# Kernel optimization log

Hardware: AMD Instinct MI355X
Metric: run time of the kernel (lower is better)

Reference implementation:

```python
"""One inference step of a hybrid autoregressive decoder trunk (DEPTH layers) for two request groups sharing the same weights.

Per layer:
  h = adaLN(RMSNorm(x), c)
  P = h @ w_in  (single combined input projection; columns split into RWKV-7 columns, pooling columns, branch-gate columns)
  branch A: RWKV-7 time mixing (token shift, data-dependent decay, vector-valued delta-rule state update, per-head group norm, bonus, output gate)
  branch B: causal multi-scale pooling (windows 2/4/8/16 on four channel groups, cumulative-sum form, minus the token, per-group linear map, per-channel scale)
  merge: sigmoid(gate_A) * (A @ w_br_rwkv) + sigmoid(gate_B) * (B @ w_br_pool), then @ w_out; residual add with adaLN gate
  channel mixer: adaLN(RMSNorm(x)) -> squared-ReLU MLP (4*D_MODEL), residual add with adaLN gate
Final RMSNorm.

Inputs:
  x_prompt (BATCH, SEQ, D_MODEL), x_sample (DEC_BATCH, DEC_SEQ, D_MODEL)
  state_shift (DEPTH, DEC_BATCH, RWKV_COLS): last projected RWKV-7 row (token-shift buffer)
  state_pool  (DEPTH, DEC_BATCH, POOL_BUF, POOL_WIDTH): last 15 pooling-input rows
  state_wkv   (DEPTH, DEC_BATCH, N_HEADS, HEAD_SIZE, HEAD_SIZE): RWKV-7 matrix state [value, key]
  c_prompt (BATCH, D_MODEL), c_sample (DEC_BATCH, D_MODEL): conditioning vectors
  followed by the weights.
Output tuple:
  (y_prompt (BATCH, SEQ, D_MODEL), y_sample (DEC_BATCH, DEC_SEQ, D_MODEL),
   new_shift_prompt (DEPTH, BATCH, RWKV_COLS), new_pool_prompt (DEPTH, BATCH, POOL_BUF, POOL_WIDTH),
   new_wkv_prompt (DEPTH, BATCH, N_HEADS, HEAD_SIZE, HEAD_SIZE),
   new_shift_sample (DEPTH, DEC_BATCH, RWKV_COLS), new_pool_sample (DEPTH, DEC_BATCH, POOL_BUF, POOL_WIDTH),
   new_wkv_sample (DEPTH, DEC_BATCH, N_HEADS, HEAD_SIZE, HEAD_SIZE))
"""
import jax, jax.numpy as jnp
from jax import lax

D_MODEL = 1024
BATCH = 8
SEQ = 2048
DEPTH = 4
DEC_BATCH = 128
DEC_SEQ = 8
PAST_LEN = 16384

MIX_WIDTH = D_MODEL // 2
HEAD_SIZE = 64
N_HEADS = MIX_WIDTH // HEAD_SIZE
D_DECAY_LORA = 64
D_AAA_LORA = 64
D_MV_LORA = 32
D_GATE_LORA = 128
POOL_WIDTH = D_MODEL // 2
POOL_WINDOWS = (2, 4, 8, 16)
N_POOL_GROUPS = len(POOL_WINDOWS)
POOL_GROUP = POOL_WIDTH // N_POOL_GROUPS
POOL_BUF = max(POOL_WINDOWS) - 1
D_FF = 4 * D_MODEL
N_BRANCHES = 2
RWKV_COLS = 3 * MIX_WIDTH + D_DECAY_LORA + D_AAA_LORA + D_GATE_LORA
IN_COLS = RWKV_COLS + POOL_WIDTH + N_BRANCHES * D_MODEL
RWKV_SPLITS = (MIX_WIDTH, 2 * MIX_WIDTH, 3 * MIX_WIDTH,
               3 * MIX_WIDTH + D_DECAY_LORA, 3 * MIX_WIDTH + D_DECAY_LORA + D_AAA_LORA)
NORM_EPS = 1e-6
GN_EPS = 64e-5


V_NAMES = ("v0", "v1", "v2")


def rms_norm(x, g):
    xf = x.astype(jnp.float32)
    y = xf * lax.rsqrt(jnp.mean(xf * xf, axis=-1, keepdims=True) + NORM_EPS)
    return (y * g.astype(jnp.float32)).astype(x.dtype)


def ada_mod(c, w, b):
    m = jax.nn.silu(c) @ w + b
    shift, scale, gate = jnp.split(m, 3, axis=-1)
    return shift[:, None], scale[:, None], gate[:, None]


def wkv7_scan(state0, r, decay, k, v, kk, a):
    def step(S, inp):
        r_t, w_t, k_t, v_t, kk_t, a_t = inp
        sa = jnp.einsum("bhvk,bhk->bhv", S, -kk_t)
        S = (S * w_t[:, :, None, :]
             + sa[..., None] * (kk_t * a_t)[:, :, None, :]
             + v_t[..., None] * k_t[:, :, None, :])
        y = jnp.einsum("bhvk,bhk->bhv", S, r_t)
        return S, y
    xs = tuple(jnp.moveaxis(t, 1, 0) for t in (r, decay, k, v, kk, a))
    S, ys = lax.scan(step, state0, xs)
    return jnp.moveaxis(ys, 0, 1), S


def rwkv7_branch(pr, shift_prev, wkv_prev, v_first, lp):
    B, T, _ = pr.shape
    f32 = jnp.float32
    pr_prev = jnp.concatenate([shift_prev[:, None, :].astype(pr.dtype), pr[:, :-1]], axis=1)
    xl = pr + (pr_prev - pr) * lp["mu_shift"]
    r, k, v, xw, xa, xg = jnp.split(xl, RWKV_SPLITS, axis=-1)
    w_logit = (lp["w0"] + jnp.tanh(xw) @ lp["w2"]).astype(f32)
    decay = jnp.exp(-jnp.exp(-jax.nn.softplus(-w_logit) - 0.5))
    a = jax.nn.sigmoid(lp["a0"] + xa @ lp["a2"])
    g = jax.nn.sigmoid(xg) @ lp["g2"]
    if v_first is None:
        v_first = v
    else:
        v = v + (v_first - v) * jax.nn.sigmoid(lp["v0"] + (v @ lp["v1"]) @ lp["v2"])
    heads = lambda t: t.reshape(B, T, N_HEADS, HEAD_SIZE).astype(f32)
    kk = heads(k * lp["k_k"])
    kk = kk * lax.rsqrt(jnp.sum(kk * kk, axis=-1, keepdims=True) + 1e-12)
    k = k * (1 + (a - 1) * lp["k_a"])
    rh, kh, vh, ah = heads(r), heads(k), heads(v), heads(a)
    y, wkv_new = wkv7_scan(wkv_prev.astype(f32), rh, heads(decay), kh, vh, kk, ah)
    mean = jnp.mean(y, axis=-1, keepdims=True)
    var = jnp.mean(jnp.square(y - mean), axis=-1, keepdims=True)
    y = ((y - mean) * lax.rsqrt(var + GN_EPS)).reshape(B, T, MIX_WIDTH)
    y = y * lp["ln_w"].astype(f32) + lp["ln_b"].astype(f32)
    bonus = jnp.sum(rh * kh * lp["r_k"].astype(f32), axis=-1, keepdims=True) * vh
    y = (y + bonus.reshape(B, T, MIX_WIDTH)).astype(pr.dtype) * g
    return y, pr[:, -1], wkv_new, v_first


def pool_branch(pp, pool_prev, pos0, lp):
    B, T, _ = pp.shape
    buf = jnp.concatenate([pool_prev.astype(pp.dtype), pp], axis=1)
    cs = jnp.pad(jnp.cumsum(buf.astype(jnp.float32), axis=1), ((0, 0), (1, 0), (0, 0)))
    pos = pos0 + jnp.arange(T, dtype=jnp.int32)
    hi = cs[:, POOL_BUF + 1:]
    means = []
    for gi, win in enumerate(POOL_WINDOWS):
        ch = slice(gi * POOL_GROUP, (gi + 1) * POOL_GROUP)
        lo = cs[:, POOL_BUF + 1 - win: POOL_BUF + 1 - win + T, ch]
        cnt = jnp.minimum(pos + 1, win).astype(jnp.float32)[None, :, None]
        means.append((hi[..., ch] - lo) / cnt)
    pooled = jnp.concatenate(means, axis=-1).astype(pp.dtype) - pp
    z = jnp.einsum("btgc,gcd->btgd", pooled.reshape(B, T, N_POOL_GROUPS, POOL_GROUP), lp["pool_w"])
    return z.reshape(B, T, POOL_WIDTH) * lp["pool_scale"], buf[:, -POOL_BUF:]


def trunk(x, c, shift0, pool0, wkv0, pos0, W):
    shifts, pools, wkvs = [], [], []
    v_first = None
    for l in range(DEPTH):
        lp = {name: arr[l] for name, arr in W.items() if name not in V_NAMES}
        if l > 0:
            lp.update({name: W[name][l - 1] for name in V_NAMES})
        sh, sc, gt = ada_mod(c, lp["w_ada_mix"], lp["b_ada_mix"])
        h = rms_norm(x, lp["norm_mix"]) * (1 + sc) + sh
        P = h @ lp["w_in"]
        pr, pp, pg = jnp.split(P, [RWKV_COLS, RWKV_COLS + POOL_WIDTH], axis=-1)
        o_r, s_shift, s_wkv, v_first = rwkv7_branch(pr, shift0[l], wkv0[l], v_first, lp)
        o_p, s_pool = pool_branch(pp, pool0[l], pos0, lp)
        g_r, g_p = jnp.split(jax.nn.sigmoid(pg), 2, axis=-1)
        merged = g_r * (o_r @ lp["w_br_rwkv"]) + g_p * (o_p @ lp["w_br_pool"])
        x = x + gt * (merged @ lp["w_out"])
        sh, sc, gt = ada_mod(c, lp["w_ada_mlp"], lp["b_ada_mlp"])
        h = rms_norm(x, lp["norm_mlp"]) * (1 + sc) + sh
        x = x + gt * (jnp.square(jax.nn.relu(h @ lp["w_ff1"])) @ lp["w_ff2"])
        shifts.append(s_shift)
        pools.append(s_pool)
        wkvs.append(s_wkv)
    y = rms_norm(x, W["norm_final"])
    return y, jnp.stack(shifts), jnp.stack(pools), jnp.stack(wkvs)


def setup_inputs(seed: int = 0) -> dict:
    key = jax.random.key(seed)
    ks = iter(jax.random.split(key, 48))
    nrm = lambda shape, s: jax.random.normal(next(ks), shape, jnp.float32) * s
    uni = lambda shape, lo, hi: jax.random.uniform(next(ks), shape, jnp.float32, lo, hi)
    L, D, M = DEPTH, D_MODEL, MIX_WIDTH
    return {
        "x_prompt": nrm((BATCH, SEQ, D), 1.0),
        "x_sample": nrm((DEC_BATCH, DEC_SEQ, D), 1.0),
        "state_shift": nrm((L, DEC_BATCH, RWKV_COLS), 1.0),
        "state_pool": nrm((L, DEC_BATCH, POOL_BUF, POOL_WIDTH), 1.0),
        "state_wkv": nrm((L, DEC_BATCH, N_HEADS, HEAD_SIZE, HEAD_SIZE), 0.3),
        "c_prompt": nrm((BATCH, D), 1.0),
        "c_sample": nrm((DEC_BATCH, D), 1.0),
        "w_ada_mix": nrm((L, D, 3 * D), 0.5 * D ** -0.5),
        "b_ada_mix": nrm((L, 3 * D), 0.02),
        "norm_mix": 1.0 + nrm((L, D), 0.1),
        "w_in": nrm((L, D, IN_COLS), D ** -0.5),
        "mu_shift": uni((L, RWKV_COLS), 0.0, 1.0),
        "w0": uni((L, M), -6.0, 0.0),
        "w2": nrm((L, D_DECAY_LORA, M), 0.1),
        "a0": nrm((L, M), 0.1),
        "a2": nrm((L, D_AAA_LORA, M), D_AAA_LORA ** -0.5),
        "g2": nrm((L, D_GATE_LORA, M), D_GATE_LORA ** -0.5),
        "v0": nrm((L - 1, M), 0.1),
        "v1": nrm((L - 1, M, D_MV_LORA), M ** -0.5),
        "v2": nrm((L - 1, D_MV_LORA, M), D_MV_LORA ** -0.5),
        "k_k": 0.85 + nrm((L, M), 0.05),
        "k_a": 1.0 + nrm((L, M), 0.1),
        "r_k": nrm((L, N_HEADS, HEAD_SIZE), 0.1),
        "ln_w": 1.0 + nrm((L, M), 0.1),
        "ln_b": nrm((L, M), 0.01),
        "pool_w": nrm((L, N_POOL_GROUPS, POOL_GROUP, POOL_GROUP), POOL_GROUP ** -0.5),
        "pool_scale": 1.0 + nrm((L, POOL_WIDTH), 0.1),
        "w_br_rwkv": nrm((L, M, D), M ** -0.5),
        "w_br_pool": nrm((L, POOL_WIDTH, D), POOL_WIDTH ** -0.5),
        "w_out": nrm((L, D, D), D ** -0.5),
        "w_ada_mlp": nrm((L, D, 3 * D), 0.5 * D ** -0.5),
        "b_ada_mlp": nrm((L, 3 * D), 0.02),
        "norm_mlp": 1.0 + nrm((L, D), 0.1),
        "w_ff1": nrm((L, D, D_FF), D ** -0.5),
        "w_ff2": nrm((L, D_FF, D), D_FF ** -0.5),
        "norm_final": 1.0 + nrm((D,), 0.1),
    }


def reference(x_prompt, x_sample, state_shift, state_pool, state_wkv, c_prompt, c_sample,
              w_ada_mix, b_ada_mix, norm_mix, w_in, mu_shift, w0, w2, a0, a2, g2, v0, v1, v2,
              k_k, k_a, r_k, ln_w, ln_b, pool_w, pool_scale, w_br_rwkv, w_br_pool, w_out,
              w_ada_mlp, b_ada_mlp, norm_mlp, w_ff1, w_ff2, norm_final):
    W = {
        "w_ada_mix": w_ada_mix, "b_ada_mix": b_ada_mix, "norm_mix": norm_mix, "w_in": w_in,
        "mu_shift": mu_shift, "w0": w0, "w2": w2, "a0": a0, "a2": a2, "g2": g2,
        "v0": v0, "v1": v1, "v2": v2, "k_k": k_k, "k_a": k_a, "r_k": r_k,
        "ln_w": ln_w, "ln_b": ln_b, "pool_w": pool_w, "pool_scale": pool_scale,
        "w_br_rwkv": w_br_rwkv, "w_br_pool": w_br_pool, "w_out": w_out,
        "w_ada_mlp": w_ada_mlp, "b_ada_mlp": b_ada_mlp, "norm_mlp": norm_mlp,
        "w_ff1": w_ff1, "w_ff2": w_ff2, "norm_final": norm_final,
    }
    Bp = x_prompt.shape[0]
    shift0 = jnp.zeros((DEPTH, Bp, RWKV_COLS), x_prompt.dtype)
    pool0 = jnp.zeros((DEPTH, Bp, POOL_BUF, POOL_WIDTH), x_prompt.dtype)
    wkv0 = jnp.zeros((DEPTH, Bp, N_HEADS, HEAD_SIZE, HEAD_SIZE), jnp.float32)
    y_prompt, shift_p, pool_p, wkv_p = trunk(x_prompt, c_prompt, shift0, pool0, wkv0, 0, W)
    y_sample, shift_s, pool_s, wkv_s = trunk(x_sample, c_sample, state_shift, state_pool,
                                             state_wkv, PAST_LEN, W)
    return (y_prompt, y_sample, shift_p, pool_p, wkv_p, shift_s, pool_s, wkv_s)
```

## Files before the change

kernel.hip:

```cpp
#include <hip/hip_runtime.h>
#include <cstdio>
#include <cstdint>

#ifndef PROBE_DUP
#define PROBE_DUP -1
#endif
#define DUPN(k) ((PROBE_DUP == (k)) ? 2 : 1)
#ifndef MK_ONE_LAUNCH
#define MK_ONE_LAUNCH 1
#endif

#define GAS __attribute__((address_space(1)))
#define LAS __attribute__((address_space(3)))
typedef unsigned short bf16;
typedef unsigned v4u __attribute__((ext_vector_type(4)));
typedef unsigned v2u __attribute__((ext_vector_type(2)));
typedef float f32x4 __attribute__((ext_vector_type(4)));
typedef float f32x2 __attribute__((ext_vector_type(2)));
typedef short bf16x8 __attribute__((ext_vector_type(8)));

constexpr int D = 1024, DEPTH = 4, NSEQ_P = 8, T_P = 2048, NSEQ_S = 128, T_S = 8;
constexpr int MP = NSEQ_P * T_P, MS = NSEQ_S * T_S, M = MP + MS;
constexpr int NSEQ = NSEQ_P + NSEQ_S;
constexpr int MIX = 512, HS = 64, NH = 8, POOLW = 512, PGRP = 128, PBUF = 15, DFF = 4096;
constexpr int RWKV_COLS = 1792, IN_COLS = 4352;
constexpr int C_R = 0, C_K = 512, C_V = 1024, C_XW = 1536, C_XA = 1600, C_XG = 1664, C_PP = 1792, C_GR = 2304, C_GP = 3328;
constexpr int MODW = 8 * 3072;
constexpr int NWAVES = 8, NTHR = 512;

enum { I_XP = 0, I_XS, I_SSHIFT, I_SPOOL, I_SWKV, I_CP, I_CS, I_WADAMIX, I_BADAMIX, I_NORMMIX, I_WIN, I_MU, I_W0, I_W2, I_A0, I_A2, I_G2,
       I_V0, I_V1, I_V2, I_KK, I_KA, I_RK, I_LNW, I_LNB, I_POOLW, I_POOLS, I_WBRR, I_WBRP, I_WOUT, I_WADAMLP, I_BADAMLP, I_NORMMLP, I_WFF1, I_WFF2, I_NORMF, N_IN };
constexpr size_t O_Y = 0, O_SHP = (size_t)M * D, O_POP = O_SHP + 4 * 8 * 1792, O_WKP = O_POP + 4 * 8 * 15 * 512, O_SHS = O_WKP + 4 * 8 * 8 * 4096,
                 O_POS = O_SHS + 4 * 128 * 1792, O_WKS = O_POS + (size_t)4 * 128 * 15 * 512, O_END = O_WKS + (size_t)4 * 128 * 8 * 4096;

constexpr size_t MiB = 1u << 20;
constexpr size_t WS_CTL = 0, CTL_ZERO_BYTES = 1 * MiB;
constexpr size_t WS_MOD = 1 * MiB;
constexpr size_t WS_SC = 14 * MiB;
constexpr size_t WS_WIN = 16 * MiB;
constexpr size_t WS_WBR = 25 * MiB;
constexpr size_t WS_WOUT = 27 * MiB;
constexpr size_t WS_WFF1 = 29 * MiB;
constexpr size_t WS_WFF2 = 37 * MiB;
constexpr size_t WS_WSM = 45 * MiB;
constexpr size_t SM_W2 = 0, SM_A2 = 65536, SM_G2 = 131072, SM_V1 = 262144, SM_V2 = 294912, SM_PW = 327680;
constexpr size_t WS_H = 48 * MiB;
constexpr size_t WS_P = 82 * MiB;
constexpr size_t WS_R = 227 * MiB, WS_K2 = 244 * MiB, WS_V = 261 * MiB, WS_KK = 278 * MiB, WS_B = 295 * MiB;
constexpr size_t WS_W = 312 * MiB;
constexpr size_t WS_ORP = 346 * MiB;
constexpr size_t WS_G = 380 * MiB;
constexpr size_t WS_VF = 397 * MiB;
constexpr size_t WS_Y = 414 * MiB;
constexpr size_t WS_END = 448 * MiB;

constexpr int CW_BAR = 4096;

constexpr int RING_BYTES = 131072, LDSCTL_OFF = RING_BYTES, MISC_OFF = LDSCTL_OFF + 320, LDS_BYTES = 147456;

typedef __bf16 bf16x2_t __attribute__((ext_vector_type(2)));
__device__ __forceinline__ unsigned cvt_pk_bf16(float lo, float hi) { f32x2 v = {lo, hi}; bf16x2_t b = __builtin_convertvector(v, bf16x2_t); return __builtin_bit_cast(unsigned, b); }
__device__ __forceinline__ float bf_lo(unsigned u) { return __builtin_bit_cast(float, u << 16); }
__device__ __forceinline__ float bf_hi(unsigned u) { return __builtin_bit_cast(float, u & 0xffff0000u); }
__device__ __forceinline__ float sigmoidf_(float x) { return 1.0f / (1.0f + __expf(-x)); }
__device__ __forceinline__ float tanhf_(float x) { return 1.0f - 2.0f / (1.0f + __expf(2.0f * x)); }
__device__ __forceinline__ float wave_sum(float v) {
#pragma unroll
    for (int o = 1; o < 64; o <<= 1) v += __shfl_xor(v, o);
    return v;
}
__device__ __forceinline__ int launder_tid() { int t = threadIdx.x; asm volatile("" : "+v"(t)); return t; }
template <int CTRL> __device__ __forceinline__ float dpp_f(float x) { return __builtin_bit_cast(float, __builtin_amdgcn_update_dpp(0, __builtin_bit_cast(int, x), CTRL, 0xF, 0xF, true)); }
__device__ __forceinline__ float row16_sum(float x) { x += dpp_f<0xB1>(x); x += dpp_f<0x4E>(x); x += dpp_f<0x141>(x); x += dpp_f<0x140>(x); return x; }
#define LDS_WAIT() asm volatile("s_waitcnt lgkmcnt(0)" ::: "memory")
#define VM_WAIT() asm volatile("s_waitcnt vmcnt(0)" ::: "memory")

namespace pg8 {
#define PG8_LAS __attribute__((address_space(3)))
typedef unsigned short bf16_t;
constexpr int BM = 256, BK = 64, HALF = 128, HTB = HALF * BK * 2, STAGE_BYTES = 8 * HTB, NXCD = 8, WGM = 8;

__host__ __device__ __forceinline__ int lds_byte(int r, int c) { const int st = (r >> 4) * 2 + (c >> 5), rr = r & 15, cc = c & 31, ob = rr * 64 + cc * 2; return st * 1024 + (ob ^ (((ob >> 9) & 1) << 5)); }
__host__ __device__ __forceinline__ void stage_rc(int b, int& R, int& C) { const int st = b / 1024, sb = b % 1024, swz = sb ^ (((sb >> 9) & 1) << 5); R = (st >> 1) * 16 + swz / 64; C = (st & 1) * 32 + (swz % 64) / 2; }
__host__ __device__ __forceinline__ int perm32(int rho) { const int n = rho >> 4, i = rho & 15; return 8 * (i >> 2) + 4 * n + (i & 3); }

struct Unit { int pm, pn; };
struct Gemm { const bf16_t* A; const bf16_t* Bt; int M, N, K; };

struct StaticOrder {
    int nM, nN, nwg, G, c;
    __host__ __device__ void init(int M_, int N_, int G_, int c_) { nM = M_ / BM; nN = N_ / BM; nwg = nM * nN; G = G_; c = c_; }
    __host__ __device__ bool next(int i, Unit& u) const {
        const long L = (long)i * G + c; if (L >= nwg) return false;
        int wgid = (int)L; { const int q = nwg / NXCD, r = nwg % NXCD, xcd = wgid % NXCD, off = wgid / NXCD; wgid = (xcd < r ? xcd * (q + 1) : r * (q + 1) + (xcd - r) * q) + off; }
        const int nig = WGM * nN, gid = wgid / nig, fm = gid * WGM, gsz = (nM - fm) < WGM ? (nM - fm) : WGM;
        u.pm = fm + ((wgid % nig) % gsz); u.pn = (wgid % nig) / gsz; return true;
    }
};

template <class Epi, class Sched, bool ALIGN_EPI = false, bool SP2 = false>
__device__ __forceinline__ void gemm_phase(PG8_LAS unsigned char* lds, const Gemm g, const Sched& S, const Epi& E) {
    const int tid = launder_tid(), wid = __builtin_amdgcn_readfirstlane(tid >> 6), lane = tid & 63, wr = wid >> 2, wc = wid & 3, fr = lane & 15, fq = lane >> 4;
    const int K = g.K, nt = K / BK;
    unsigned voffA[2], voffB[2];
#pragma unroll
    for (int i = 0; i < 2; ++i) { int R, C; stage_rc(tid * 16 + i * 8192, R, C); const int Rb = (R & ~31) + perm32(R & 31);
        voffA[i] = (unsigned)(R * K + C) * 2u; voffB[i] = (unsigned)(Rb * K + C) * 2u; }
    const size_t kstep = (size_t)(BK * 2);
    const size_t hstep = (size_t)HALF * K * 2;
    const size_t tstep = 2 * hstep;
    const unsigned ldsw = (unsigned)wid * 1024u;
    const int aoff = lds_byte(wr * 64 + fr, fq * 8), boff = lds_byte(wc * 32 + fr, fq * 8);
#define PG8_SA(b, h) (((b) * 2 + (h)) * HTB)
#define PG8_SB(b, h) ((4 + (b) * 2 + (h)) * HTB)
#define PG8_STAGE(bufoff, gbase, voff) do { _Pragma("unroll") for (int _i = 0; _i < 2; ++_i) \
        __builtin_amdgcn_global_load_lds((const unsigned*)((const char*)(gbase) + (voff)[_i]), (PG8_LAS unsigned*)(lds + (bufoff) + ldsw + _i * 8192), 16, 0, 0); } while (0)
#define PG8_LDA(dst, b, h) do { _Pragma("unroll") for (int m = 0; m < 4; ++m) _Pragma("unroll") for (int k = 0; k < 2; ++k) dst[m][k] = *(const PG8_LAS bf16x8*)(lds + PG8_SA(b, h) + aoff + m * 2048 + k * 1024); } while (0)
#define PG8_LDB(dst, b, h) do { _Pragma("unroll") for (int n = 0; n < 2; ++n) _Pragma("unroll") for (int k = 0; k < 2; ++k) dst[n][k] = *(const PG8_LAS bf16x8*)(lds + PG8_SB(b, h) + boff + n * 2048 + k * 1024); } while (0)
#define PG8_MMA(ai, bj, At, Bt) do { __builtin_amdgcn_s_setprio(1); _Pragma("unroll") for (int m = 0; m < 4; ++m) _Pragma("unroll") for (int n = 0; n < 2; ++n) _Pragma("unroll") for (int k = 0; k < 2; ++k) \
        acc[ai][bj][m][n] = __builtin_amdgcn_mfma_f32_16x16x32_bf16(Bt[n][k], At[m][k], acc[ai][bj][m][n], 0, 0, 0); __builtin_amdgcn_s_setprio(0); } while (0)
#define PG8_WAIT_V(n) asm volatile("s_waitcnt vmcnt(" #n ")" ::: "memory")
#define PG8_WAIT_L(n) asm volatile("s_waitcnt lgkmcnt(" #n ")" ::: "memory")
#define PG8_BAR __builtin_amdgcn_s_barrier()
#define PG8_SCHED __builtin_amdgcn_sched_barrier(0)
    Unit cur, nxt; int ui = 0;
    if (!S.next(0, cur)) return;
    f32x4 acc[2][2][4][2];
#pragma unroll
    for (int a = 0; a < 2; ++a)
#pragma unroll
        for (int b = 0; b < 2; ++b)
#pragma unroll
            for (int m = 0; m < 4; ++m)
#pragma unroll
                for (int n = 0; n < 2; ++n) acc[a][b][m][n] = (f32x4){0.f, 0.f, 0.f, 0.f};
    bf16x8 At[4][2], B0[2][2], B1[2][2];
    const char* cA = (const char*)g.A + (size_t)cur.pm * tstep; const char* cB = (const char*)g.Bt + (size_t)cur.pn * tstep;
    if constexpr (SP2) {
        PG8_STAGE(PG8_SB(0, 0), cB, voffB); PG8_STAGE(PG8_SB(0, 1), cB + hstep, voffB); PG8_STAGE(PG8_SA(0, 0), cA, voffA); PG8_STAGE(PG8_SA(0, 1), cA + hstep, voffA);
        if (wr == 1) PG8_BAR;
        PG8_WAIT_V(2); PG8_BAR;
        PG8_STAGE(PG8_SB(1, 0), cB + kstep, voffB); PG8_STAGE(PG8_SA(1, 0), cA + kstep, voffA); PG8_STAGE(PG8_SB(1, 1), cB + hstep + kstep, voffB);
        PG8_WAIT_V(6); PG8_BAR;
    } else {
        PG8_STAGE(PG8_SB(0, 0), cB, voffB); PG8_STAGE(PG8_SA(0, 0), cA, voffA); PG8_STAGE(PG8_SB(0, 1), cB + hstep, voffB); PG8_STAGE(PG8_SA(0, 1), cA + hstep, voffA);
        if (wr == 1) PG8_BAR;
        PG8_WAIT_V(4); PG8_BAR;
        PG8_STAGE(PG8_SB(1, 0), cB + kstep, voffB); PG8_STAGE(PG8_SA(1, 0), cA + kstep, voffA); PG8_STAGE(PG8_SB(1, 1), cB + hstep + kstep, voffB);
        PG8_WAIT_V(6); PG8_BAR;
    }
    for (;;) {
        const bool has_next = S.next(ui + 1, nxt);
        const char* nA = has_next ? (const char*)g.A + (size_t)nxt.pm * tstep : cA; const char* nB = has_next ? (const char*)g.Bt + (size_t)nxt.pn * tstep : cB;
        for (int t = 0; t < nt; t += 2) {
            const bool last = (t == nt - 2);
            const char* a1 = cA + (size_t)(t + 1) * kstep;
            const char* a2 = last ? nA : cA + (size_t)(t + 2) * kstep; const char* b2 = last ? nB : cB + (size_t)(t + 2) * kstep;
            const char* a3 = a2 + kstep; const char* b3 = b2 + kstep;
            if constexpr (Epi::HOOK) { if (t == E.hook_t) E.hook(acc, cur, wr, wc, fr, fq); }
            if constexpr (SP2) {
            PG8_LDB(B0, 0, 0); PG8_LDB(B1, 0, 1); PG8_SCHED; PG8_LDA(At, 0, 0); PG8_STAGE(PG8_SA(1, 1), a1 + hstep, voffA);
            PG8_WAIT_V(8); PG8_WAIT_L(0); PG8_BAR; PG8_MMA(0, 0, At, B0); PG8_MMA(0, 1, At, B1); PG8_BAR; PG8_SCHED;
            PG8_LDA(At, 0, 1); PG8_STAGE(PG8_SB(0, 0), b2, voffB); PG8_STAGE(PG8_SB(0, 1), b2 + hstep, voffB); PG8_STAGE(PG8_SA(0, 0), a2, voffA);
            PG8_WAIT_V(8); PG8_WAIT_L(0); PG8_BAR; PG8_MMA(1, 0, At, B0); PG8_MMA(1, 1, At, B1); PG8_BAR; PG8_SCHED;
            PG8_LDB(B0, 1, 0); PG8_LDB(B1, 1, 1); PG8_SCHED; PG8_LDA(At, 1, 0); PG8_STAGE(PG8_SA(0, 1), a2 + hstep, voffA);
            PG8_WAIT_V(8); PG8_WAIT_L(0); PG8_BAR; PG8_MMA(0, 0, At, B0); PG8_MMA(0, 1, At, B1); PG8_BAR; PG8_SCHED;
            PG8_LDA(At, 1, 1); PG8_STAGE(PG8_SB(1, 0), b3, voffB); PG8_STAGE(PG8_SB(1, 1), b3 + hstep, voffB); PG8_STAGE(PG8_SA(1, 0), a3, voffA);
            PG8_WAIT_V(8); PG8_WAIT_L(0); PG8_BAR; PG8_MMA(1, 0, At, B0); PG8_MMA(1, 1, At, B1); PG8_BAR; PG8_SCHED;
            } else {
            PG8_LDB(B0, 0, 0); PG8_SCHED; PG8_LDA(At, 0, 0); PG8_STAGE(PG8_SA(1, 1), a1 + hstep, voffA);
            PG8_WAIT_L(8); PG8_BAR; PG8_WAIT_L(0); PG8_MMA(0, 0, At, B0); PG8_BAR; PG8_SCHED;
            PG8_LDB(B1, 0, 1); PG8_STAGE(PG8_SB(0, 0), b2, voffB);
            PG8_BAR; PG8_WAIT_L(0); PG8_MMA(0, 1, At, B1); PG8_BAR;
            PG8_LDA(At, 0, 1); PG8_STAGE(PG8_SA(0, 0), a2, voffA);
            PG8_BAR; PG8_WAIT_L(0); PG8_MMA(1, 0, At, B0); PG8_BAR; PG8_SCHED;
            PG8_STAGE(PG8_SB(0, 1), b2 + hstep, voffB);
            PG8_WAIT_V(6); PG8_BAR; PG8_MMA(1, 1, At, B1); PG8_BAR;
            PG8_LDB(B0, 1, 0); PG8_SCHED; PG8_LDA(At, 1, 0); PG8_STAGE(PG8_SA(0, 1), a2 + hstep, voffA);
            PG8_WAIT_L(8); PG8_BAR; PG8_WAIT_L(0); PG8_MMA(0, 0, At, B0); PG8_BAR; PG8_SCHED;
            PG8_LDB(B1, 1, 1); PG8_STAGE(PG8_SB(1, 0), b3, voffB);
            PG8_BAR; PG8_WAIT_L(0); PG8_MMA(0, 1, At, B1); PG8_BAR;
            PG8_LDA(At, 1, 1); PG8_STAGE(PG8_SA(1, 0), a3, voffA);
            PG8_BAR; PG8_WAIT_L(0); PG8_MMA(1, 0, At, B0); PG8_BAR; PG8_SCHED;
            PG8_STAGE(PG8_SB(1, 1), b3 + hstep, voffB);
            PG8_WAIT_V(6); PG8_BAR; PG8_MMA(1, 1, At, B1); PG8_BAR;
            }
        }
        if constexpr (ALIGN_EPI) { if (wr == 0) PG8_BAR; }
        E(acc, cur, wr, wc, fr, fq);
        if (!has_next) break;
#pragma unroll
        for (int a = 0; a < 2; ++a)
#pragma unroll
            for (int b = 0; b < 2; ++b)
#pragma unroll
                for (int m = 0; m < 4; ++m)
#pragma unroll
                    for (int n = 0; n < 2; ++n) acc[a][b][m][n] = (f32x4){0.f, 0.f, 0.f, 0.f};
        cur = nxt; cA = nA; cB = nB; ++ui;
        if constexpr (ALIGN_EPI) { if (wr == 1) PG8_BAR; }
    }
    PG8_WAIT_V(0);
    if constexpr (!ALIGN_EPI) { if (wr == 0) PG8_BAR; }
    PG8_BAR;
#undef PG8_SA
#undef PG8_SB
#undef PG8_STAGE
#undef PG8_LDA
#undef PG8_LDB
#undef PG8_MMA
#undef PG8_WAIT_V
#undef PG8_WAIT_L
#undef PG8_BAR
#undef PG8_SCHED
}
}

__device__ __forceinline__ int row_seq(int m) { return m < MP ? (m >> 11) : NSEQ_P + ((m - MP) >> 3); }
__device__ __forceinline__ int row_t(int m) { return m < MP ? (m & (T_P - 1)) : ((m - MP) & (T_S - 1)); }

struct EpiBase { static constexpr bool HOOK = false; int hook_t; };

struct EpiStoreBf16 {
    static constexpr bool HOOK = false; int hook_t;
    bf16* O; int ldc; int act;
    __device__ __forceinline__ void hook_apply(int, int, f32x4&, f32x4&) const {}
    __device__ __forceinline__ void apply(int row, int col, f32x4 v0, f32x4 v1) const {
        if (act == 1) {
#pragma unroll
            for (int j = 0; j < 4; ++j) { float a = fmaxf(v0[j], 0.f), b = fmaxf(v1[j], 0.f); v0[j] = a * a; v1[j] = b * b; } }
        v4u w; w.x = cvt_pk_bf16(v0[0], v0[1]); w.y = cvt_pk_bf16(v0[2], v0[3]); w.z = cvt_pk_bf16(v1[0], v1[1]); w.w = cvt_pk_bf16(v1[2], v1[3]);
        *(v4u*)(O + (size_t)row * ldc + col) = w;
    }
    __device__ __forceinline__ void hook(f32x4 (&)[2][2][4][2], const pg8::Unit&, int, int, int, int) const {}
    __device__ __forceinline__ void operator()(const f32x4 (&acc)[2][2][4][2], const pg8::Unit& u, int wr, int wc, int fr, int fq) const {
        asm volatile("" : "+v"(fr), "+v"(fq));
        const int row0 = u.pm * 256 + wr * 64 + fr, col0 = u.pn * 256 + wc * 32 + 8 * fq;
#pragma unroll
        for (int ai = 0; ai < 2; ++ai)
#pragma unroll
            for (int m = 0; m < 4; ++m) { bf16* rowp = O + (size_t)(row0 + ai * 128 + m * 16) * ldc + col0;
#pragma unroll
                for (int bj = 0; bj < 2; ++bj) { f32x4 v0 = acc[ai][bj][m][0], v1 = acc[ai][bj][m][1];
                    if (act == 1) {
#pragma unroll
                        for (int j = 0; j < 4; ++j) { float a = fmaxf(v0[j], 0.f), b = fmaxf(v1[j], 0.f); v0[j] = a * a; v1[j] = b * b; } }
                    v4u w; w.x = cvt_pk_bf16(v0[0], v0[1]); w.y = cvt_pk_bf16(v0[2], v0[3]); w.z = cvt_pk_bf16(v1[0], v1[1]); w.w = cvt_pk_bf16(v1[2], v1[3]);
                    *(v4u*)(rowp + bj * 128) = w; } }
    }
};

struct EpiMod {
    static constexpr bool HOOK = false; int hook_t;
    float* O; const float* bmix; const float* bmlp;
    __device__ __forceinline__ void hook(f32x4 (&)[2][2][4][2], const pg8::Unit&, int, int, int, int) const {}
    __device__ __forceinline__ void operator()(const f32x4 (&acc)[2][2][4][2], const pg8::Unit& u, int wr, int wc, int fr, int fq) const {
        asm volatile("" : "+v"(fr), "+v"(fq));
        const int row0 = u.pm * 256 + wr * 64 + fr, col0 = u.pn * 256 + wc * 32 + 8 * fq;
        const int mat = (u.pn * 256) / 3072, l = mat >> 1, which = mat & 1;
        const float* bias = (which ? bmlp : bmix) + l * 3072 - mat * 3072;
#pragma unroll
        for (int ai = 0; ai < 2; ++ai)
#pragma unroll
            for (int m = 0; m < 4; ++m) { const int row = row0 + ai * 128 + m * 16; if (row >= NSEQ) continue;
#pragma unroll
                for (int bj = 0; bj < 2; ++bj) { const int col = col0 + bj * 128;
                    const f32x4 b0 = *(const f32x4*)(bias + col), b1 = *(const f32x4*)(bias + col + 4);
                    *(f32x4*)(O + (size_t)row * MODW + col) = acc[ai][bj][m][0] + b0; *(f32x4*)(O + (size_t)row * MODW + col + 4) = acc[ai][bj][m][1] + b1; } }
    }
};

struct EpiRes {
    static constexpr bool HOOK = false; int hook_t;
    float* X; const float* gate;
    __device__ __forceinline__ void hook_apply(int, int, f32x4&, f32x4&) const {}
    __device__ __forceinline__ void apply(int row, int col, f32x4 v0, f32x4 v1) const {
        const float* gr = gate + (size_t)row_seq(row) * MODW + col; float* xr = X + (size_t)row * D + col;
        const f32x4 g0 = *(const f32x4*)gr, g1 = *(const f32x4*)(gr + 4);
        f32x4 x0 = *(const f32x4*)xr, x1 = *(const f32x4*)(xr + 4);
        x0 += g0 * v0; x1 += g1 * v1;
        *(f32x4*)xr = x0; *(f32x4*)(xr + 4) = x1;
    }
    __device__ __forceinline__ void hook(f32x4 (&)[2][2][4][2], const pg8::Unit&, int, int, int, int) const {}
    __device__ __forceinline__ void operator()(const f32x4 (&acc)[2][2][4][2], const pg8::Unit& u, int wr, int wc, int fr, int fq) const {
        asm volatile("" : "+v"(fr), "+v"(fq));
        const int row0 = u.pm * 256 + wr * 64 + fr, col0 = u.pn * 256 + wc * 32 + 8 * fq;
#pragma unroll
        for (int ai = 0; ai < 2; ++ai)
#pragma unroll
            for (int m = 0; m < 4; ++m) { const int row = row0 + ai * 128 + m * 16; const float* gr = gate + (size_t)row_seq(row) * MODW; float* xr = X + (size_t)row * D;
#pragma unroll
                for (int bj = 0; bj < 2; ++bj) { const int col = col0 + bj * 128;
                    const f32x4 g0 = *(const f32x4*)(gr + col), g1 = *(const f32x4*)(gr + col + 4);
                    f32x4 x0 = *(const f32x4*)(xr + col), x1 = *(const f32x4*)(xr + col + 4);
                    x0 += g0 * acc[ai][bj][m][0]; x1 += g1 * acc[ai][bj][m][1];
                    *(f32x4*)(xr + col) = x0; *(f32x4*)(xr + col + 4) = x1; } }
    }
};

struct EpiMerge {
    static constexpr bool HOOK = true; int hook_t;
    const bf16* P; bf16* O;
    __device__ __forceinline__ void hook_apply(int row, int col, f32x4& v0, f32x4& v1) const {
        const bf16* pr = P + (size_t)row * IN_COLS + col; const v4u a = *(const v4u*)(pr + C_GR), b = *(const v4u*)(pr + C_GP);
        const float ga[8] = {bf_lo(a.x), bf_hi(a.x), bf_lo(a.y), bf_hi(a.y), bf_lo(a.z), bf_hi(a.z), bf_lo(a.w), bf_hi(a.w)};
        const float gb[8] = {bf_lo(b.x), bf_hi(b.x), bf_lo(b.y), bf_hi(b.y), bf_lo(b.z), bf_hi(b.z), bf_lo(b.w), bf_hi(b.w)};
#pragma unroll
        for (int j = 0; j < 4; ++j) { v0[j] *= (1.0f + __expf(-gb[j])) / (1.0f + __expf(-ga[j])); v1[j] *= (1.0f + __expf(-gb[4 + j])) / (1.0f + __expf(-ga[4 + j])); }
    }
    __device__ __forceinline__ void apply(int row, int col, f32x4 v0, f32x4 v1) const {
        const v4u b = *(const v4u*)(P + (size_t)row * IN_COLS + C_GP + col);
        const float gb[8] = {bf_lo(b.x), bf_hi(b.x), bf_lo(b.y), bf_hi(b.y), bf_lo(b.z), bf_hi(b.z), bf_lo(b.w), bf_hi(b.w)};
#pragma unroll
        for (int j = 0; j < 4; ++j) { v0[j] *= sigmoidf_(gb[j]); v1[j] *= sigmoidf_(gb[4 + j]); }
        v4u w; w.x = cvt_pk_bf16(v0[0], v0[1]); w.y = cvt_pk_bf16(v0[2], v0[3]); w.z = cvt_pk_bf16(v1[0], v1[1]); w.w = cvt_pk_bf16(v1[2], v1[3]);
        *(v4u*)(O + (size_t)row * D + col) = w;
    }
    __device__ __forceinline__ void hook(f32x4 (&acc)[2][2][4][2], const pg8::Unit& u, int wr, int wc, int fr, int fq) const {
        asm volatile("" : "+v"(fr), "+v"(fq));
        const int row0 = u.pm * 256 + wr * 64 + fr, col0 = u.pn * 256 + wc * 32 + 8 * fq;
#pragma unroll
        for (int ai = 0; ai < 2; ++ai)
#pragma unroll
            for (int m = 0; m < 4; ++m) { const bf16* pr = P + (size_t)(row0 + ai * 128 + m * 16) * IN_COLS + col0;
#pragma unroll
                for (int bj = 0; bj < 2; ++bj) { const v4u a = *(const v4u*)(pr + C_GR + bj * 128), b = *(const v4u*)(pr + C_GP + bj * 128);
                    float ga[8] = {bf_lo(a.x), bf_hi(a.x), bf_lo(a.y), bf_hi(a.y), bf_lo(a.z), bf_hi(a.z), bf_lo(a.w), bf_hi(a.w)};
                    float gb[8] = {bf_lo(b.x), bf_hi(b.x), bf_lo(b.y), bf_hi(b.y), bf_lo(b.z), bf_hi(b.z), bf_lo(b.w), bf_hi(b.w)};
#pragma unroll
                    for (int j = 0; j < 4; ++j) { acc[ai][bj][m][0][j] *= (1.0f + __expf(-gb[j])) / (1.0f + __expf(-ga[j]));
                                                  acc[ai][bj][m][1][j] *= (1.0f + __expf(-gb[4 + j])) / (1.0f + __expf(-ga[4 + j])); } } }
    }
    __device__ __forceinline__ void operator()(const f32x4 (&acc)[2][2][4][2], const pg8::Unit& u, int wr, int wc, int fr, int fq) const {
        asm volatile("" : "+v"(fr), "+v"(fq));
        const int row0 = u.pm * 256 + wr * 64 + fr, col0 = u.pn * 256 + wc * 32 + 8 * fq;
#pragma unroll
        for (int ai = 0; ai < 2; ++ai)
#pragma unroll
            for (int m = 0; m < 4; ++m) { const size_t row = (size_t)(row0 + ai * 128 + m * 16); const bf16* pr = P + row * IN_COLS + col0;
#pragma unroll
                for (int bj = 0; bj < 2; ++bj) { const v4u b = *(const v4u*)(pr + C_GP + bj * 128);
                    float gb[8] = {bf_lo(b.x), bf_hi(b.x), bf_lo(b.y), bf_hi(b.y), bf_lo(b.z), bf_hi(b.z), bf_lo(b.w), bf_hi(b.w)};
                    f32x4 v0 = acc[ai][bj][m][0], v1 = acc[ai][bj][m][1];
#pragma unroll
                    for (int j = 0; j < 4; ++j) { v0[j] *= sigmoidf_(gb[j]); v1[j] *= sigmoidf_(gb[4 + j]); }
                    v4u w; w.x = cvt_pk_bf16(v0[0], v0[1]); w.y = cvt_pk_bf16(v0[2], v0[3]); w.z = cvt_pk_bf16(v1[0], v1[1]); w.w = cvt_pk_bf16(v1[2], v1[3]);
                    *(v4u*)(O + row * D + col0 + bj * 128) = w; } }
    }
};

#define MFMA16(a, b, c) __builtin_amdgcn_mfma_f32_16x16x32_bf16((a), (b), (c), 0, 0, 0)
template <class Epi>
__device__ __forceinline__ void sgemm_tiles(LAS unsigned char* lds, const bf16* A, const bf16* Bt, int N, int K, const Epi& E, int t0, int tstep, int tend) {
    const int tid = launder_tid(), wid = __builtin_amdgcn_readfirstlane(tid >> 6), lane = tid & 63, fr = lane & 15, fq = lane >> 4, wm = wid & 3, wn = wid >> 2;
    int R, C; pg8::stage_rc(tid * 16, R, C);
    const int Rb = (R & ~31) + pg8::perm32(R & 31);
    const unsigned ldsw = (unsigned)wid * 1024u;
    const int aoff = pg8::lds_byte(wm * 16 + fr, fq * 8), boff = 8192 + pg8::lds_byte(wn * 32 + fr, fq * 8);
    const int nk = K / 64;
#define SG_STAGE(slot, kt) do { __builtin_amdgcn_global_load_lds((const unsigned*)(ag + (size_t)(kt) * 64), (LAS unsigned*)(lds + (slot) * 16384 + ldsw), 16, 0, 0); \
                                __builtin_amdgcn_global_load_lds((const unsigned*)(bg + (size_t)(kt) * 64), (LAS unsigned*)(lds + (slot) * 16384 + 8192 + ldsw), 16, 0, 0); } while (0)
    for (int t = t0; t < tend; t += tstep) {
        const int rt = t & 15, ct = t >> 4, r0 = MP + 64 * rt, c0 = 64 * ct;
        const bf16* ag = A + (size_t)(r0 + R) * K + C; const bf16* bg = Bt + (size_t)(c0 + Rb) * K + C;
        f32x4 acc0 = (f32x4){0.f, 0.f, 0.f, 0.f}, acc1 = acc0;
        SG_STAGE(0, 0); SG_STAGE(1, 1); SG_STAGE(2, 2);
        for (int kt = 0; kt < nk; ++kt) {
            if (kt + 2 < nk) asm volatile("s_waitcnt vmcnt(4)" ::: "memory"); else if (kt + 1 < nk) asm volatile("s_waitcnt vmcnt(2)" ::: "memory"); else asm volatile("s_waitcnt vmcnt(0)" ::: "memory");
            __builtin_amdgcn_s_barrier();
            if (kt + 3 < nk) SG_STAGE((kt + 3) & 3, kt + 3);
            if constexpr (Epi::HOOK) { if (kt == E.hook_t) E.hook_apply(r0 + wm * 16 + fr, c0 + wn * 32 + 8 * fq, acc0, acc1); }
            const LAS unsigned char* sl = lds + (kt & 3) * 16384;
            const bf16x8 a0 = *(const LAS bf16x8*)(sl + aoff), a1 = *(const LAS bf16x8*)(sl + aoff + 1024);
            const bf16x8 b00 = *(const LAS bf16x8*)(sl + boff), b01 = *(const LAS bf16x8*)(sl + boff + 1024), b10 = *(const LAS bf16x8*)(sl + boff + 2048), b11 = *(const LAS bf16x8*)(sl + boff + 3072);
            acc0 = MFMA16(b00, a0, acc0); acc1 = MFMA16(b10, a0, acc1);
            acc0 = MFMA16(b01, a1, acc0); acc1 = MFMA16(b11, a1, acc1);
        }
        E.apply(r0 + wm * 16 + fr, c0 + wn * 32 + 8 * fq, acc0, acc1);
        __builtin_amdgcn_s_barrier();
    }
#undef SG_STAGE
}

#define XB_TMO      128
#define XB_XCNT(j)  (256  + 64 * (j))
#define XB_XSUB(j)  (1280 + 64 * (j))
#define XB_XGEN(j)  (2304 + 64 * (j))
#define XB_TOP      3328
#define XB_TOPGEN   3392
#define XCD_BAR_WORDS 3456
#define XB_SPIN_CAP (1u << 22)

__device__ __forceinline__ unsigned xb_ld(unsigned* p)              { return __hip_atomic_load(p, __ATOMIC_RELAXED, __HIP_MEMORY_SCOPE_AGENT); }
__device__ __forceinline__ unsigned xb_add(unsigned* p, unsigned v) { return __hip_atomic_fetch_add(p, v, __ATOMIC_RELAXED, __HIP_MEMORY_SCOPE_AGENT); }
__device__ __forceinline__ unsigned xb_xcc_id() { return (unsigned)__builtin_amdgcn_s_getreg((3 << 11) | 20) & 0xFu; }
#define XB_SPIN(cond, bar) do { unsigned _sp = 0; while (cond) { __builtin_amdgcn_s_sleep(1); \
    if ((++_sp & 255u) == 0u) { if (xb_ld(&(bar)[XB_TMO])) break; if (_sp > XB_SPIN_CAP) { atomicAdd(&(bar)[XB_TMO], 1u); break; } } } } while (0)

struct XcdBarrier { unsigned* bar; unsigned x; volatile LAS unsigned* st; };

__device__ __forceinline__ XcdBarrier xcd_barrier_post(unsigned* bar, volatile LAS unsigned* st) {
    XcdBarrier b; b.bar = bar; b.x = xb_xcc_id(); b.st = st;
    if (threadIdx.x == 0) (void)xb_add(&bar[XB_XCNT(b.x)], 1u);
    return b;
}
__device__ __forceinline__ void xcd_barrier_complete(unsigned* bar, unsigned x, unsigned& nloc, unsigned& nx) {
    const unsigned G = gridDim.x * gridDim.y * gridDim.z;
    unsigned sum, cnt, mine, sp = 0u;
    for (;;) {
        sum = 0u; cnt = 0u; mine = 0u;
#pragma unroll
        for (unsigned j = 0; j < 16; ++j) { const unsigned c = xb_ld(&bar[XB_XCNT(j)]); sum += c; cnt += (c > 0u) ? 1u : 0u; mine = (j == x) ? c : mine; }
        if (sum == G) break;
        __builtin_amdgcn_s_sleep(1);
        if ((++sp & 255u) == 0u) { if (xb_ld(&bar[XB_TMO])) break; if (sp > XB_SPIN_CAP) { atomicAdd(&bar[XB_TMO], 1u); break; } }
    }
    nloc = mine > 0u ? mine : 1u; nx = cnt > 0u ? cnt : 1u;
}
__device__ __forceinline__ void xcd_barrier(const XcdBarrier& b) {
    asm volatile("s_waitcnt vmcnt(0)" ::: "memory");
    __syncthreads();
    if (threadIdx.x == 0) {
        unsigned* bar = b.bar;
        __builtin_amdgcn_s_waitcnt(0);
        unsigned nloc = b.st[0], nx = b.st[1];
        if (nloc == 0u) { xcd_barrier_complete(bar, b.x, nloc, nx); b.st[0] = nloc; b.st[1] = nx; }
        const unsigned old = xb_add(&bar[XB_XSUB(b.x)], 1u);
        const unsigned gen = old / nloc;
        if (old + 1u == (gen + 1u) * nloc) {
            __builtin_amdgcn_fence(__ATOMIC_RELEASE, "agent");
            asm volatile("s_waitcnt vmcnt(0)" ::: "memory");
            const unsigned og = xb_add(&bar[XB_TOP], 1u);
            const unsigned tg = og / nx;
            if (og + 1u == (tg + 1u) * nx) xb_add(&bar[XB_TOPGEN], 1u);
            else XB_SPIN(xb_ld(&bar[XB_TOPGEN]) == tg, bar);
            __builtin_amdgcn_fence(__ATOMIC_ACQUIRE, "agent");
            xb_add(&bar[XB_XGEN(b.x)], 1u);
            asm volatile("s_waitcnt vmcnt(0)" ::: "memory");
        } else {
            XB_SPIN(xb_ld(&bar[XB_XGEN(b.x)]) == gen, bar);
            __builtin_amdgcn_fence(__ATOMIC_ACQUIRE, "agent");
            asm volatile("s_waitcnt vmcnt(0)" ::: "memory");
        }
    }
    __syncthreads();
}

struct Args { const float* in[N_IN]; float* out; unsigned char* ws; int ph_lo, ph_hi; };

__device__ __forceinline__ void transpose_item(const float* W, int N, bf16* WT, int ldt, int item, LAS float* scr, int lane) {
    const int nblk = N / 32, kb = item / nblk, nb = item % nblk, k0 = 64 * kb, n0 = 32 * nb;
#pragma unroll 8
    for (int i = 0; i < 32; ++i) { const int kk = 2 * i + (lane >> 5); scr[kk * 33 + (lane & 31)] = W[(size_t)(k0 + kk) * N + n0 + (lane & 31)]; }
    LDS_WAIT(); asm volatile("" ::: "memory");
    const int c = lane & 7;
#pragma unroll
    for (int j = 0; j < 4; ++j) { const int n = (lane >> 3) + 8 * j; const LAS float* s = scr + (8 * c) * 33 + n;
        v4u o; o.x = cvt_pk_bf16(s[0 * 33], s[1 * 33]); o.y = cvt_pk_bf16(s[2 * 33], s[3 * 33]); o.z = cvt_pk_bf16(s[4 * 33], s[5 * 33]); o.w = cvt_pk_bf16(s[6 * 33], s[7 * 33]);
        *(v4u*)(WT + (size_t)(n0 + n) * ldt + k0 + 8 * c) = o; }
    LDS_WAIT(); asm volatile("" ::: "memory");
}

struct PrepCtx {
    const bf16* P; const float* sshift; const float* spool; const float* mu;
};
__device__ __forceinline__ void load_xl8(const PrepCtx& c, int m, int seq, int t, int col, float (&o)[8]) {
    const v4u cu = *(const v4u*)(c.P + (size_t)m * IN_COLS + col);
    float cur[8] = {bf_lo(cu.x), bf_hi(cu.x), bf_lo(cu.y), bf_hi(cu.y), bf_lo(cu.z), bf_hi(cu.z), bf_lo(cu.w), bf_hi(cu.w)};
    float pv[8];
    if (t > 0) { const v4u pu = *(const v4u*)(c.P + (size_t)(m - 1) * IN_COLS + col);
        pv[0] = bf_lo(pu.x); pv[1] = bf_hi(pu.x); pv[2] = bf_lo(pu.y); pv[3] = bf_hi(pu.y); pv[4] = bf_lo(pu.z); pv[5] = bf_hi(pu.z); pv[6] = bf_lo(pu.w); pv[7] = bf_hi(pu.w); }
    else if (seq >= NSEQ_P) { const float* s = c.sshift + (size_t)(seq - NSEQ_P) * RWKV_COLS + col; const f32x4 a = *(const f32x4*)s, b = *(const f32x4*)(s + 4);
        pv[0] = a[0]; pv[1] = a[1]; pv[2] = a[2]; pv[3] = a[3]; pv[4] = b[0]; pv[5] = b[1]; pv[6] = b[2]; pv[7] = b[3]; }
    else {
#pragma unroll
        for (int i = 0; i < 8; ++i) pv[i] = 0.f; }
    const f32x4 m0 = *(const f32x4*)(c.mu + col), m1 = *(const f32x4*)(c.mu + col + 4);
#pragma unroll
    for (int i = 0; i < 4; ++i) { o[i] = cur[i] + (pv[i] - cur[i]) * m0[i]; o[4 + i] = cur[4 + i] + (pv[4 + i] - cur[4 + i]) * m1[i]; }
}
__device__ __forceinline__ void load_xl4(const PrepCtx& c, int m, int seq, int t, int col, float (&o)[4]) {
    const v2u cu = *(const v2u*)(c.P + (size_t)m * IN_COLS + col);
    float cur[4] = {bf_lo(cu.x), bf_hi(cu.x), bf_lo(cu.y), bf_hi(cu.y)};
    float pv[4];
    if (t > 0) { const v2u pu = *(const v2u*)(c.P + (size_t)(m - 1) * IN_COLS + col); pv[0] = bf_lo(pu.x); pv[1] = bf_hi(pu.x); pv[2] = bf_lo(pu.y); pv[3] = bf_hi(pu.y); }
    else if (seq >= NSEQ_P) { const f32x4 a = *(const f32x4*)(c.sshift + (size_t)(seq - NSEQ_P) * RWKV_COLS + col); pv[0] = a[0]; pv[1] = a[1]; pv[2] = a[2]; pv[3] = a[3]; }
    else { pv[0] = pv[1] = pv[2] = pv[3] = 0.f; }
    const f32x4 m0 = *(const f32x4*)(c.mu + col);
#pragma unroll
    for (int i = 0; i < 4; ++i) o[i] = cur[i] + (pv[i] - cur[i]) * m0[i];
}
__device__ __forceinline__ bf16x8 pack8(const float (&f)[8]) {
    v4u u; u.x = cvt_pk_bf16(f[0], f[1]); u.y = cvt_pk_bf16(f[2], f[3]); u.z = cvt_pk_bf16(f[4], f[5]); u.w = cvt_pk_bf16(f[6], f[7]);
    return __builtin_bit_cast(bf16x8, u);
}
__device__ __forceinline__ v2u pack4(float a, float b, float c, float d) { v2u u; u.x = cvt_pk_bf16(a, b); u.y = cvt_pk_bf16(c, d); return u; }

__global__ void __launch_bounds__(NTHR, 2) mk_fwd(Args args) {
    extern __shared__ __attribute__((aligned(16))) unsigned char lds_raw[];
    LAS unsigned char* lds = (LAS unsigned char*)lds_raw;
    const int G = gridDim.x, NGW = G * NWAVES;
#define PH_IDS() const int tid = launder_tid(), lane = tid & 63, wave = __builtin_amdgcn_readfirstlane(tid >> 6), gw = blockIdx.x * NWAVES + wave; LAS float* scr = (LAS float*)(lds + wave * 16384); (void)lane; (void)gw; (void)scr
    unsigned char* ws = args.ws;
    float* out = args.out;
    unsigned* ctl = (unsigned*)(ws + WS_CTL);
    volatile LAS unsigned* MISC = (volatile LAS unsigned*)(lds + MISC_OFF);
    for (int u = threadIdx.x; u < (LDS_BYTES - LDSCTL_OFF) / 4; u += NTHR) ((LAS unsigned*)(lds + LDSCTL_OFF))[u] = 0u;
    __syncthreads();
    const int lo = args.ph_lo, hi = args.ph_hi;
    XcdBarrier bar; bar.bar = ctl + CW_BAR; bar.x = 0; bar.st = nullptr;
    if (hi - lo > 1) bar = xcd_barrier_post(ctl + CW_BAR, MISC + 8);
#define IN(k) (lo <= (k) && (k) < hi)
#define SEAM(k) do { if (IN(k) && IN((k) + 1)) xcd_barrier(bar); } while (0)
#define SAMPLE_TILES(Abuf, Btp, N_, K_, E_, nbig) do { const int nt_ = 16 * ((N_) / 64), rem_ = (nbig) % G; int first_ = 0, cnt_ = G; if (rem_ > 0 && rem_ <= G / 2) { first_ = rem_; cnt_ = G - rem_; } \
        if ((int)blockIdx.x >= first_) sgemm_tiles(lds, Abuf, Btp, N_, K_, E_, (int)blockIdx.x - first_, cnt_, nt_); } while (0)

    float* X = out + O_Y;
    float* MOD = (float*)(ws + WS_MOD);
    bf16* SC = (bf16*)(ws + WS_SC);
    bf16* H = (bf16*)(ws + WS_H);
    bf16* P = (bf16*)(ws + WS_P);
    bf16* Rb = (bf16*)(ws + WS_R); bf16* K2b = (bf16*)(ws + WS_K2); bf16* Vb = (bf16*)(ws + WS_V); bf16* KKb = (bf16*)(ws + WS_KK); bf16* Bb = (bf16*)(ws + WS_B);
    float* Wd = (float*)(ws + WS_W);
    bf16* ORP = (bf16*)(ws + WS_ORP); bf16* Gb = (bf16*)(ws + WS_G); bf16* VF = (bf16*)(ws + WS_VF);
    float* Y = (float*)(ws + WS_Y);
    bf16* WIN_T = (bf16*)(ws + WS_WIN); bf16* WBR_T = (bf16*)(ws + WS_WBR); bf16* WOUT_T = (bf16*)(ws + WS_WOUT); bf16* WFF1_T = (bf16*)(ws + WS_WFF1); bf16* WFF2_T = (bf16*)(ws + WS_WFF2);
    bf16* W2T = (bf16*)(ws + WS_WSM + SM_W2); bf16* A2T = (bf16*)(ws + WS_WSM + SM_A2); bf16* G2T = (bf16*)(ws + WS_WSM + SM_G2);
    bf16* V1T = (bf16*)(ws + WS_WSM + SM_V1); bf16* V2T = (bf16*)(ws + WS_WSM + SM_V2); bf16* PWT = (bf16*)(ws + WS_WSM + SM_PW);
    bf16* ADA_T = P;

    int ph = 0;
    if (IN(ph)) for (int rep_ = 0; rep_ < DUPN(10); ++rep_) { PH_IDS();
        constexpr int I_ADA = (D / 64) * (3072 / 32);
        for (int it = gw; it < 8 * I_ADA; it += NGW) { const int mat = it / I_ADA, r = it % I_ADA, l = mat >> 1, which = mat & 1;
            const float* W = (which ? args.in[I_WADAMLP] : args.in[I_WADAMIX]) + (size_t)l * D * 3072;
            transpose_item(W, 3072, ADA_T + (size_t)mat * 3072 * D, D, r, scr, lane); }
        for (int r = gw; r < 256; r += NGW) {
            const float* c = r < NSEQ_P ? args.in[I_CP] + (size_t)r * D : args.in[I_CS] + (size_t)(r - NSEQ_P) * D;
#pragma unroll
            for (int j = 0; j < 4; ++j) { f32x4 v = (f32x4){0.f, 0.f, 0.f, 0.f}; if (r < NSEQ) v = *(const f32x4*)(c + 4 * lane + 256 * j);
#pragma unroll
                for (int i = 0; i < 4; ++i) v[i] = v[i] * sigmoidf_(v[i]);
                *(v2u*)(SC + (size_t)r * D + 4 * lane + 256 * j) = pack4(v[0], v[1], v[2], v[3]); } }
        for (int m = gw; m < M; m += NGW) {
            const float* src = m < MP ? args.in[I_XP] + (size_t)m * D : args.in[I_XS] + (size_t)(m - MP) * D;
#pragma unroll
            for (int j = 0; j < 4; ++j) *(f32x4*)(X + (size_t)m * D + 4 * lane + 256 * j) = *(const f32x4*)(src + 4 * lane + 256 * j); }
    }
    SEAM(ph); ++ph;
    if (IN(ph)) for (int rep_ = 0; rep_ < DUPN(11); ++rep_) {
        pg8::Gemm g{SC, ADA_T, 256, MODW, D}; pg8::StaticOrder S; S.init(256, MODW, G, (int)blockIdx.x);
        EpiMod E{0, MOD, args.in[I_BADAMIX], args.in[I_BADAMLP]};
        pg8::gemm_phase<EpiMod, pg8::StaticOrder, true, true>(lds, g, S, E);
    }
    SEAM(ph); ++ph;

    for (int l = 0; l < DEPTH; ++l) {
        const float* modmix = MOD + (size_t)(2 * l) * 3072;
        const float* modmlp = MOD + (size_t)(2 * l + 1) * 3072;
        if (IN(ph)) for (int rep_ = 0; rep_ < DUPN(0); ++rep_) { PH_IDS();
            constexpr int N_IN_ = (D / 64) * (IN_COLS / 32), N_BR = (MIX / 64) * (D / 32), N_OUT = (D / 64) * (D / 32), N_F1 = (D / 64) * (DFF / 32), N_F2 = (DFF / 64) * (D / 32);
            constexpr int N_W2 = 1 * 16, N_G2 = 2 * 16, N_V1 = 8 * 1, N_PW = 4 * (2 * 4);
            constexpr int TOT = N_IN_ + 2 * N_BR + N_OUT + N_F1 + N_F2 + 2 * N_W2 + N_G2 + N_V1 + N_PW;
            for (int it = gw; it < TOT; it += NGW) { int r = it;
                if (r < N_IN_) { transpose_item(args.in[I_WIN] + (size_t)l * D * IN_COLS, IN_COLS, WIN_T, D, r, scr, lane); continue; } r -= N_IN_;
                if (r < N_BR) { transpose_item(args.in[I_WBRR] + (size_t)l * MIX * D, D, WBR_T, D, r, scr, lane); continue; } r -= N_BR;
                if (r < N_BR) { transpose_item(args.in[I_WBRP] + (size_t)l * POOLW * D, D, WBR_T + MIX, D, r, scr, lane); continue; } r -= N_BR;
                if (r < N_OUT) { transpose_item(args.in[I_WOUT] + (size_t)l * D * D, D, WOUT_T, D, r, scr, lane); continue; } r -= N_OUT;
                if (r < N_F1) { transpose_item(args.in[I_WFF1] + (size_t)l * D * DFF, DFF, WFF1_T, D, r, scr, lane); continue; } r -= N_F1;
                if (r < N_F2) { transpose_item(args.in[I_WFF2] + (size_t)l * DFF * D, D, WFF2_T, DFF, r, scr, lane); continue; } r -= N_F2;
                if (r < N_W2) { transpose_item(args.in[I_W2] + (size_t)l * 64 * MIX, MIX, W2T, 64, r, scr, lane); continue; } r -= N_W2;
                if (r < N_W2) { transpose_item(args.in[I_A2] + (size_t)l * 64 * MIX, MIX, A2T, 64, r, scr, lane); continue; } r -= N_W2;
                if (r < N_G2) { transpose_item(args.in[I_G2] + (size_t)l * 128 * MIX, MIX, G2T, 128, r, scr, lane); continue; } r -= N_G2;
                if (r < N_V1) { if (l > 0) transpose_item(args.in[I_V1] + (size_t)(l - 1) * MIX * 32, 32, V1T, MIX, r, scr, lane); continue; } r -= N_V1;
                { const int gi = r / 8; transpose_item(args.in[I_POOLW] + ((size_t)l * 4 + gi) * PGRP * PGRP, PGRP, PWT + (size_t)gi * PGRP * PGRP, PGRP, r % 8, scr, lane); }
            }
            if (l > 0) {
                const float* v2 = args.in[I_V2] + (size_t)(l - 1) * 32 * MIX;
                for (int e = blockIdx.x * NTHR + tid; e < 32 * MIX; e += G * NTHR) { const int n = e >> 5, k = e & 31; V2T[e] = (bf16)(cvt_pk_bf16(v2[(size_t)k * MIX + n], 0.f) & 0xffffu); }
            }
            const float* nw = args.in[I_NORMMIX] + (size_t)l * D;
            for (int m = gw; m < M; m += NGW) {
                const float* xr = X + (size_t)m * D; const float* mo = modmix + (size_t)row_seq(m) * MODW;
                f32x4 v[4]; float s = 0.f;
#pragma unroll
                for (int j = 0; j < 4; ++j) { v[j] = *(const f32x4*)(xr + 4 * lane + 256 * j); s += (v[j][0] * v[j][0] + v[j][1] * v[j][1]) + (v[j][2] * v[j][2] + v[j][3] * v[j][3]); }
                const float rstd = 1.0f / sqrtf(wave_sum(s) * (1.0f / D) + 1e-6f);
#pragma unroll
                for (int j = 0; j < 4; ++j) { const int c = 4 * lane + 256 * j; const f32x4 g = *(const f32x4*)(nw + c), sh = *(const f32x4*)(mo + c), sc = *(const f32x4*)(mo + 1024 + c);
                    f32x4 o;
#pragma unroll
                    for (int i = 0; i < 4; ++i) o[i] = v[j][i] * rstd * g[i] * (1.0f + sc[i]) + sh[i];
                    *(v2u*)(H + (size_t)m * D + c) = pack4(o[0], o[1], o[2], o[3]); }
            }
        }
        SEAM(ph); ++ph;
        if (IN(ph)) for (int rep_ = 0; rep_ < DUPN(1); ++rep_) {
            pg8::Gemm g{H, WIN_T, MP, IN_COLS, D}; pg8::StaticOrder S; S.init(MP, IN_COLS, G, (int)blockIdx.x);
            EpiStoreBf16 E{0, P, IN_COLS, 0};
            pg8::gemm_phase<EpiStoreBf16, pg8::StaticOrder, true, true>(lds, g, S, E);
            SAMPLE_TILES(H, WIN_T, IN_COLS, D, E, (MP / 256) * (IN_COLS / 256));
        }
        SEAM(ph); ++ph;
        if (IN(ph)) for (int rep_ = 0; rep_ < DUPN(2); ++rep_) { PH_IDS();
            PrepCtx pc; pc.P = P; pc.sshift = args.in[I_SSHIFT] + (size_t)l * NSEQ_S * RWKV_COLS; pc.spool = args.in[I_SPOOL] + (size_t)l * NSEQ_S * PBUF * POOLW; pc.mu = args.in[I_MU] + (size_t)l * RWKV_COLS;
            const float* w0 = args.in[I_W0] + (size_t)l * MIX; const float* a0 = args.in[I_A0] + (size_t)l * MIX;
            const float* kkw = args.in[I_KK] + (size_t)l * MIX; const float* kaw = args.in[I_KA] + (size_t)l * MIX;
            const float* v0 = l > 0 ? args.in[I_V0] + (size_t)(l - 1) * MIX : nullptr;
            const float* pscale = args.in[I_POOLS] + (size_t)l * POOLW;
            constexpr int NTILE = M / 16, NTASK = 6 * NTILE + NSEQ;
            for (int task = gw; task < NTASK; task += NGW) {
                int ln_ = lane; asm volatile("" : "+v"(ln_));
                const int tok = ln_ & 15, q = ln_ >> 4;
                if (task >= 6 * NTILE) {
                    const int seq = task - 6 * NTILE;
                    if (seq < NSEQ_P) {
                        const int mlast = seq * T_P + T_P - 1;
                        float* so = out + O_SHP + ((size_t)l * NSEQ_P + seq) * RWKV_COLS;
                        for (int c = lane; c < RWKV_COLS; c += 64) so[c] = bf_lo((unsigned)P[(size_t)mlast * IN_COLS + c]);
                        float* po = out + O_POP + ((size_t)l * NSEQ_P + seq) * PBUF * POOLW;
                        for (int e = lane; e < PBUF * POOLW; e += 64) { const int i = e >> 9, c = e & 511; po[e] = bf_lo((unsigned)P[(size_t)(mlast - 14 + i) * IN_COLS + C_PP + c]); }
                    } else {
                        const int b = seq - NSEQ_P, mfirst = MP + b * T_S;
                        float* so = out + O_SHS + ((size_t)l * NSEQ_S + b) * RWKV_COLS;
                        for (int c = lane; c < RWKV_COLS; c += 64) so[c] = bf_lo((unsigned)P[(size_t)(mfirst + T_S - 1) * IN_COLS + c]);
                        float* po = out + O_POS + ((size_t)l * NSEQ_S + b) * PBUF * POOLW; const float* sp = pc.spool + (size_t)b * PBUF * POOLW;
                        for (int e = lane; e < PBUF * POOLW; e += 64) { const int i = e >> 9, c = e & 511;
                            po[e] = i < 7 ? sp[(size_t)(8 + i) * POOLW + c] : bf_lo((unsigned)P[(size_t)(mfirst + i - 7) * IN_COLS + C_PP + c]); }
                    }
                    continue;
                }
                const int type = task / NTILE, tile = task % NTILE, m = tile * 16 + tok, seq = row_seq(m), t = row_t(m);
                if (type == 0) {
#pragma unroll 2
                    for (int cb = q; cb < 64; cb += 4) { float x[8]; load_xl8(pc, m, seq, t, C_R + 8 * cb, x);
                        *(bf16x8*)(Rb + (size_t)m * MIX + 8 * cb) = pack8(x); }
                    if (l == 0)
#pragma unroll 2
                    for (int cb = q; cb < 64; cb += 4) { float x[8]; load_xl8(pc, m, seq, t, C_V + 8 * cb, x); const bf16x8 pk = pack8(x);
                        *(bf16x8*)(Vb + (size_t)m * MIX + 8 * cb) = pk; *(bf16x8*)(VF + (size_t)m * MIX + 8 * cb) = pk; }
                } else if (type == 1) {
                    bf16x8 af[2];
#pragma unroll
                    for (int ks = 0; ks < 2; ++ks) { float x[8]; load_xl8(pc, m, seq, t, C_XW + 32 * ks + 8 * q, x);
#pragma unroll
                        for (int i = 0; i < 8; ++i) x[i] = tanhf_(x[i]);
                        af[ks] = pack8(x); }
#pragma unroll 2
                    for (int nt = 0; nt < 32; ++nt) { f32x4 acc = (f32x4){0.f, 0.f, 0.f, 0.f};
#pragma unroll
                        for (int ks = 0; ks < 2; ++ks) { const bf16x8 wf = *(const bf16x8*)(W2T + (size_t)(16 * nt + tok) * 64 + 32 * ks + 8 * q); acc = MFMA16(wf, af[ks], acc); }
                        const int c = 16 * nt + 4 * q; const f32x4 w0v = *(const f32x4*)(w0 + c); f32x4 o;
#pragma unroll
                        for (int r = 0; r < 4; ++r) o[r] = __expf(-0.6065306597126334f * sigmoidf_(w0v[r] + acc[r]));
                        *(f32x4*)(Wd + (size_t)m * MIX + c) = o; }
                } else if (type == 2) {
                    bf16x8 af[2];
#pragma unroll
                    for (int ks = 0; ks < 2; ++ks) { float x[8]; load_xl8(pc, m, seq, t, C_XA + 32 * ks + 8 * q, x); af[ks] = pack8(x); }
#pragma unroll 1
                    for (int hh = 0; hh < NH; ++hh) {
                        float kv[4][4], av[4][4], kkv[4][4]; float ss = 0.f;
#pragma unroll
                        for (int n4 = 0; n4 < 4; ++n4) { const int nt = 4 * hh + n4; f32x4 acc = (f32x4){0.f, 0.f, 0.f, 0.f};
#pragma unroll
                            for (int ks = 0; ks < 2; ++ks) { const bf16x8 wf = *(const bf16x8*)(A2T + (size_t)(16 * nt + tok) * 64 + 32 * ks + 8 * q); acc = MFMA16(wf, af[ks], acc); }
                            const int c = 16 * nt + 4 * q; const f32x4 a0v = *(const f32x4*)(a0 + c), kkwv = *(const f32x4*)(kkw + c);
                            load_xl4(pc, m, seq, t, C_K + c, kv[n4]);
#pragma unroll
                            for (int r = 0; r < 4; ++r) { av[n4][r] = sigmoidf_(a0v[r] + acc[r]); kkv[n4][r] = kv[n4][r] * kkwv[r]; ss += kkv[n4][r] * kkv[n4][r]; } }
                        ss += __shfl_xor(ss, 16); ss += __shfl_xor(ss, 32);
                        const float rn = 1.0f / sqrtf(ss + 1e-12f);
#pragma unroll
                        for (int n4 = 0; n4 < 4; ++n4) { const int c = 16 * (4 * hh + n4) + 4 * q; const f32x4 kav = *(const f32x4*)(kaw + c);
                            float k2[4], kn[4], bb[4];
#pragma unroll
                            for (int r = 0; r < 4; ++r) { kn[r] = kkv[n4][r] * rn; k2[r] = kv[n4][r] * (1.0f + (av[n4][r] - 1.0f) * kav[r]); bb[r] = kn[r] * av[n4][r]; }
                            *(v2u*)(K2b + (size_t)m * MIX + c) = pack4(k2[0], k2[1], k2[2], k2[3]);
                            *(v2u*)(KKb + (size_t)m * MIX + c) = pack4(kn[0], kn[1], kn[2], kn[3]);
                            *(v2u*)(Bb + (size_t)m * MIX + c) = pack4(bb[0], bb[1], bb[2], bb[3]); }
                    }
                } else if (type == 3) {
                    bf16x8 af[4];
#pragma unroll
                    for (int ks = 0; ks < 4; ++ks) { float x[8]; load_xl8(pc, m, seq, t, C_XG + 32 * ks + 8 * q, x);
#pragma unroll
                        for (int i = 0; i < 8; ++i) x[i] = sigmoidf_(x[i]);
                        af[ks] = pack8(x); }
#pragma unroll 2
                    for (int nt = 0; nt < 32; ++nt) { f32x4 acc = (f32x4){0.f, 0.f, 0.f, 0.f};
#pragma unroll
                        for (int ks = 0; ks < 4; ++ks) { const bf16x8 wf = *(const bf16x8*)(G2T + (size_t)(16 * nt + tok) * 128 + 32 * ks + 8 * q); acc = MFMA16(wf, af[ks], acc); }
                        *(v2u*)(Gb + (size_t)m * MIX + 16 * nt + 4 * q) = pack4(acc[0], acc[1], acc[2], acc[3]); }
                } else if (type == 4) {
                    if (l > 0) {
                        f32x4 a1[2] = {(f32x4){0.f, 0.f, 0.f, 0.f}, (f32x4){0.f, 0.f, 0.f, 0.f}};
#pragma unroll 2
                        for (int ks = 0; ks < 16; ++ks) { float x[8]; load_xl8(pc, m, seq, t, C_V + 32 * ks + 8 * q, x); const bf16x8 af = pack8(x);
#pragma unroll
                            for (int nt = 0; nt < 2; ++nt) { const bf16x8 wf = *(const bf16x8*)(V1T + (size_t)(16 * nt + tok) * MIX + 32 * ks + 8 * q); a1[nt] = MFMA16(wf, af, a1[nt]); } }
                        float tt[8] = {a1[0][0], a1[0][1], a1[0][2], a1[0][3], a1[1][0], a1[1][1], a1[1][2], a1[1][3]};
                        const bf16x8 tf = pack8(tt);
#pragma unroll 2
                        for (int nt = 0; nt < 32; ++nt) {
                            const v2u wa = *(const v2u*)(V2T + (size_t)(16 * nt + tok) * 32 + 4 * q), wb = *(const v2u*)(V2T + (size_t)(16 * nt + tok) * 32 + 16 + 4 * q);
                            v4u wu; wu.x = wa.x; wu.y = wa.y; wu.z = wb.x; wu.w = wb.y;
                            const f32x4 acc = MFMA16(__builtin_bit_cast(bf16x8, wu), tf, ((f32x4){0.f, 0.f, 0.f, 0.f}));
                            const int c = 16 * nt + 4 * q; float vv[4]; load_xl4(pc, m, seq, t, C_V + c, vv);
                            const f32x4 v0v = *(const f32x4*)(v0 + c); const v2u vfu = *(const v2u*)(VF + (size_t)m * MIX + c);
                            const float vf[4] = {bf_lo(vfu.x), bf_hi(vfu.x), bf_lo(vfu.y), bf_hi(vfu.y)}; float o[4];
#pragma unroll
                            for (int r = 0; r < 4; ++r) o[r] = vv[r] + (vf[r] - vv[r]) * sigmoidf_(v0v[r] + acc[r]);
                            *(v2u*)(Vb + (size_t)m * MIX + c) = pack4(o[0], o[1], o[2], o[3]); }
                    }
                } else {
#pragma unroll 1
                    for (int gi = 0; gi < 4; ++gi) { const int win = 2 << gi; bf16x8 af[4];
#pragma unroll
                        for (int ks = 0; ks < 4; ++ks) { const int c = PGRP * gi + 32 * ks + 8 * q; float sum[8], cur[8];
                            __builtin_amdgcn_sched_barrier(0);
#pragma unroll
                            for (int i = 0; i < 8; ++i) { sum[i] = 0.f; cur[i] = 0.f; }
#pragma unroll 2
                            for (int i = 0; i < win; ++i) { const int tt = t - i; float x[8];
                                if (tt >= 0) { const v4u u = *(const v4u*)(P + (size_t)(m - i) * IN_COLS + C_PP + c);
                                    x[0] = bf_lo(u.x); x[1] = bf_hi(u.x); x[2] = bf_lo(u.y); x[3] = bf_hi(u.y); x[4] = bf_lo(u.z); x[5] = bf_hi(u.z); x[6] = bf_lo(u.w); x[7] = bf_hi(u.w); }
                                else if (seq >= NSEQ_P) { const float* s = pc.spool + ((size_t)(seq - NSEQ_P) * PBUF + (PBUF + tt)) * POOLW + c; const f32x4 a = *(const f32x4*)s, b = *(const f32x4*)(s + 4);
                                    x[0] = a[0]; x[1] = a[1]; x[2] = a[2]; x[3] = a[3]; x[4] = b[0]; x[5] = b[1]; x[6] = b[2]; x[7] = b[3]; }
                                else {
#pragma unroll
                                    for (int j = 0; j < 8; ++j) x[j] = 0.f; }
#pragma unroll
                                for (int j = 0; j < 8; ++j) { sum[j] += x[j]; if (i == 0) cur[j] = x[j]; } }
                            const float inv = 1.0f / (float)((seq < NSEQ_P && t + 1 < win) ? t + 1 : win);
#pragma unroll
                            for (int j = 0; j < 8; ++j) sum[j] = sum[j] * inv - cur[j];
                            af[ks] = pack8(sum); }
#pragma unroll 2
                        for (int nt = 0; nt < 8; ++nt) { f32x4 acc = (f32x4){0.f, 0.f, 0.f, 0.f};
#pragma unroll
                            for (int ks = 0; ks < 4; ++ks) { const bf16x8 wf = *(const bf16x8*)(PWT + ((size_t)gi * PGRP + 16 * nt + tok) * PGRP + 32 * ks + 8 * q); acc = MFMA16(wf, af[ks], acc); }
                            const int d = PGRP * gi + 16 * nt + 4 * q; const f32x4 sc = *(const f32x4*)(pscale + d);
                            *(v2u*)(ORP + (size_t)m * D + MIX + d) = pack4(acc[0] * sc[0], acc[1] * sc[1], acc[2] * sc[2], acc[3] * sc[3]); } }
                }
            }
        }
        SEAM(ph); ++ph;
        if (IN(ph)) for (int rep_ = 0; rep_ < DUPN(3); ++rep_) { PH_IDS();
            constexpr int SB_F = 5 * 1024 + 256 + 4096;
            LAS float* lbase = (LAS float*)lds;
            constexpr int NITEM = NSEQ * NH * 4;
            const bool is_ld = wave >= 4;
            const int rl = lane >> 4, kq = lane & 15, lrow = (wave & 3) * 4 + rl;
            const int j = tid - 256, js = j >> 4, jk = (j & 15) * 4, jr = j & 15;
            for (int item = blockIdx.x; item < NITEM; item += G) {
                const int seq = item >> 5, hh = (item >> 2) & 7, qtr = item & 3;
                const int T = seq < NSEQ_P ? T_P : T_S, mbase = seq < NSEQ_P ? seq * T_P : MP + (seq - NSEQ_P) * T_S;
                const int CH = T < 16 ? T : 16, nch = T / CH;
                const int vg = 16 * qtr + lrow;
                f32x4 S = (f32x4){0.f, 0.f, 0.f, 0.f};
                if (!is_ld && seq >= NSEQ_P) S = *(const f32x4*)(args.in[I_SWKV] + ((((size_t)l * NSEQ_S + (seq - NSEQ_P)) * NH + hh) * HS + vg) * HS + 4 * kq);
                f32x4 pw = (f32x4){0.f, 0.f, 0.f, 0.f}; v2u pkk = (v2u){0u, 0u}, pb = pkk, pk = pkk, pr = pkk; unsigned short pv = 0;
                const bool sact = is_ld && js < CH;
#define SCAN_LOAD(c0) do { if (sact) { const size_t mm = (size_t)(mbase + (c0) + js) * MIX + 64 * hh; pw = *(const f32x4*)(Wd + mm + jk); pkk = *(const v2u*)(KKb + mm + jk); pb = *(const v2u*)(Bb + mm + jk); \
                    pk = *(const v2u*)(K2b + mm + jk); pr = *(const v2u*)(Rb + mm + jk); pv = Vb[mm + 16 * qtr + jr]; } } while (0)
#define SCAN_STORE(bf) do { if (sact) { LAS float* b_ = lbase + (bf) * SB_F; *(LAS f32x4*)(b_ + js * 64 + jk) = pw; *(LAS f32x4*)(b_ + 1024 + js * 64 + jk) = (f32x4){bf_lo(pkk.x), bf_hi(pkk.x), bf_lo(pkk.y), bf_hi(pkk.y)}; \
                    *(LAS f32x4*)(b_ + 2048 + js * 64 + jk) = (f32x4){-bf_lo(pb.x), -bf_hi(pb.x), -bf_lo(pb.y), -bf_hi(pb.y)}; *(LAS f32x4*)(b_ + 3072 + js * 64 + jk) = (f32x4){bf_lo(pk.x), bf_hi(pk.x), bf_lo(pk.y), bf_hi(pk.y)}; \
                    *(LAS f32x4*)(b_ + 4096 + js * 64 + jk) = (f32x4){bf_lo(pr.x), bf_hi(pr.x), bf_lo(pr.y), bf_hi(pr.y)}; b_[5120 + js * 16 + jr] = bf_lo((unsigned)pv); } } while (0)
#define SCAN_YOUT(bf, c0) do { if (sact) { const LAS float* y_ = lbase + (bf) * SB_F + 5376 + js * 256 + jr * 16; const f32x4 a_ = *(const LAS f32x4*)y_, b2_ = *(const LAS f32x4*)(y_ + 4), c_ = *(const LAS f32x4*)(y_ + 8), d_ = *(const LAS f32x4*)(y_ + 12); \
                    const f32x4 t_ = (a_ + b2_) + (c_ + d_); Y[(size_t)(mbase + (c0) + js) * MIX + 64 * hh + 16 * qtr + jr] = (t_[0] + t_[1]) + (t_[2] + t_[3]); } } while (0)
                SCAN_LOAD(0);
                SCAN_STORE(0);
                if (nch > 1) SCAN_LOAD(CH);
                __syncthreads();
                for (int ch = 0; ch < nch; ++ch) {
                    const int bf = ch & 1;
                    if (is_ld) {
                        if (ch + 1 < nch) SCAN_STORE(bf ^ 1);
                        if (ch + 2 < nch) SCAN_LOAD((ch + 2) * CH);
                        if (ch > 0) SCAN_YOUT(bf ^ 1, (ch - 1) * CH);
                    } else {
                        const LAS float* b_ = lbase + bf * SB_F;
                        LAS float* yp_ = lbase + bf * SB_F + 5376 + lrow * 16 + kq;
                        f32x2 Slo = __builtin_shufflevector(S, S, 0, 1), Shi = __builtin_shufflevector(S, S, 2, 3);
#define SCAN_CP(X, s2) { const f32x2 vv2 = (f32x2){vv##X, vv##X}; \
                                f32x2 dp = Slo * __builtin_shufflevector(kk4##X, kk4##X, 0, 1); dp = Shi * __builtin_shufflevector(kk4##X, kk4##X, 2, 3) + dp; \
                                const float sa = row16_sum(dp[0] + dp[1]); \
                                const f32x2 sa2 = (f32x2){sa, sa}; \
                                f32x2 tlo = Slo * __builtin_shufflevector(w4##X, w4##X, 0, 1), thi = Shi * __builtin_shufflevector(w4##X, w4##X, 2, 3); \
                                tlo = vv2 * __builtin_shufflevector(k4##X, k4##X, 0, 1) + tlo; thi = vv2 * __builtin_shufflevector(k4##X, k4##X, 2, 3) + thi; \
                                Slo = sa2 * __builtin_shufflevector(nb4##X, nb4##X, 0, 1) + tlo; Shi = sa2 * __builtin_shufflevector(nb4##X, nb4##X, 2, 3) + thi; \
                                f32x2 yp = Slo * __builtin_shufflevector(r4##X, r4##X, 0, 1); yp = Shi * __builtin_shufflevector(r4##X, r4##X, 2, 3) + yp; \
                                yv[s2] = yp[0] + yp[1]; }
#define SCAN_ALD(X, s) asm volatile("ds_read_b128 %0, %6 offset:%8\n\tds_read_b128 %1, %6 offset:%9\n\tds_read_b128 %2, %6 offset:%10\n\tds_read_b128 %3, %6 offset:%11\n\tds_read_b128 %4, %6 offset:%12\n\tds_read_b32 %5, %7 offset:%13" \
                                : "=&v"(w4##X), "=&v"(kk4##X), "=&v"(nb4##X), "=&v"(k4##X), "=&v"(r4##X), "=&v"(vv##X) : "v"(a4_), "v"(av_), "n"((s) * 256), "n"(4096 + (s) * 256), "n"(8192 + (s) * 256), "n"(12288 + (s) * 256), "n"(16384 + (s) * 256), "n"(20480 + (s) * 64)); \
                                __builtin_amdgcn_sched_barrier(0);
#define SCAN_AW(X) __builtin_amdgcn_sched_barrier(0); asm volatile("s_waitcnt lgkmcnt(0)" : "+v"(w4##X), "+v"(kk4##X), "+v"(nb4##X), "+v"(k4##X), "+v"(r4##X), "+v"(vv##X)); __builtin_amdgcn_sched_barrier(0);
#define SCAN_PAIR(s) SCAN_ALD(B, (s) + 1) SCAN_CP(A, s) SCAN_AW(B) SCAN_ALD(A, (s) + 2) SCAN_CP(B, (s) + 1) SCAN_AW(A)
                        float yv[16];
                        if (CH == 16) {
                            const unsigned a4_ = (unsigned)(unsigned long long)(b_ + 4 * kq), av_ = (unsigned)(unsigned long long)(b_ + lrow);
                            f32x4 w4A, kk4A, nb4A, k4A, r4A, w4B, kk4B, nb4B, k4B, r4B; float vvA, vvB;
                            SCAN_ALD(A, 0) SCAN_AW(A)
                            SCAN_PAIR(0) SCAN_PAIR(2) SCAN_PAIR(4) SCAN_PAIR(6) SCAN_PAIR(8) SCAN_PAIR(10) SCAN_PAIR(12)
                            SCAN_ALD(B, 15) SCAN_CP(A, 14) SCAN_AW(B) SCAN_CP(B, 15)
#pragma unroll
                            for (int s2 = 0; s2 < 16; ++s2) yp_[s2 * 256] = yv[s2];
                        } else {
#pragma unroll
                            for (int s2 = 0; s2 < 8; ++s2) {
                                const f32x4 w4Z = *(const LAS f32x4*)(b_ + s2 * 64 + 4 * kq), kk4Z = *(const LAS f32x4*)(b_ + 1024 + s2 * 64 + 4 * kq), nb4Z = *(const LAS f32x4*)(b_ + 2048 + s2 * 64 + 4 * kq),
                                            k4Z = *(const LAS f32x4*)(b_ + 3072 + s2 * 64 + 4 * kq), r4Z = *(const LAS f32x4*)(b_ + 4096 + s2 * 64 + 4 * kq); const float vvZ = b_[5120 + s2 * 16 + lrow];
                                SCAN_CP(Z, s2) }
#pragma unroll
                            for (int s2 = 0; s2 < 8; ++s2) yp_[s2 * 256] = yv[s2];
                        }
#undef SCAN_ALD
#undef SCAN_AW
#undef SCAN_CP
#undef SCAN_PAIR
                        S = (f32x4){Slo[0], Slo[1], Shi[0], Shi[1]};
                    }
                    __syncthreads();
                }
                if (is_ld) SCAN_YOUT((nch - 1) & 1, (nch - 1) * CH);
                else { float* so = seq < NSEQ_P ? out + O_WKP + ((((size_t)l * NSEQ_P + seq) * NH + hh) * HS + vg) * HS + 4 * kq
                                                : out + O_WKS + ((((size_t)l * NSEQ_S + (seq - NSEQ_P)) * NH + hh) * HS + vg) * HS + 4 * kq;
                    *(f32x4*)so = S; }
                __syncthreads();
            }
#undef SCAN_LOAD
#undef SCAN_STORE
#undef SCAN_YOUT
        }
        SEAM(ph); ++ph;
        if (IN(ph)) for (int rep_ = 0; rep_ < DUPN(4); ++rep_) { PH_IDS();
            const float* lnw = args.in[I_LNW] + (size_t)l * MIX; const float* lnb = args.in[I_LNB] + (size_t)l * MIX; const float* rk = args.in[I_RK] + (size_t)l * MIX;
            const int c = 8 * lane;
            for (int m = gw; m < M; m += NGW) {
                const f32x4 y0 = *(const f32x4*)(Y + (size_t)m * MIX + c), y1 = *(const f32x4*)(Y + (size_t)m * MIX + c + 4);
                float y[8] = {y0[0], y0[1], y0[2], y0[3], y1[0], y1[1], y1[2], y1[3]};
                float s = 0.f;
#pragma unroll
                for (int i = 0; i < 8; ++i) s += y[i];
                s += __shfl_xor(s, 1); s += __shfl_xor(s, 2); s += __shfl_xor(s, 4);
                const float mean = s * (1.0f / 64.0f); float q2 = 0.f;
#pragma unroll
                for (int i = 0; i < 8; ++i) { y[i] -= mean; q2 += y[i] * y[i]; }
                q2 += __shfl_xor(q2, 1); q2 += __shfl_xor(q2, 2); q2 += __shfl_xor(q2, 4);
                const float rstd = 1.0f / sqrtf(q2 * (1.0f / 64.0f) + 64e-5f);
                const v4u ru = *(const v4u*)(Rb + (size_t)m * MIX + c), ku = *(const v4u*)(K2b + (size_t)m * MIX + c), vu = *(const v4u*)(Vb + (size_t)m * MIX + c), gu = *(const v4u*)(Gb + (size_t)m * MIX + c);
                const float rr[8] = {bf_lo(ru.x), bf_hi(ru.x), bf_lo(ru.y), bf_hi(ru.y), bf_lo(ru.z), bf_hi(ru.z), bf_lo(ru.w), bf_hi(ru.w)};
                const float kk[8] = {bf_lo(ku.x), bf_hi(ku.x), bf_lo(ku.y), bf_hi(ku.y), bf_lo(ku.z), bf_hi(ku.z), bf_lo(ku.w), bf_hi(ku.w)};
                const float vv[8] = {bf_lo(vu.x), bf_hi(vu.x), bf_lo(vu.y), bf_hi(vu.y), bf_lo(vu.z), bf_hi(vu.z), bf_lo(vu.w), bf_hi(vu.w)};
                const float gg[8] = {bf_lo(gu.x), bf_hi(gu.x), bf_lo(gu.y), bf_hi(gu.y), bf_lo(gu.z), bf_hi(gu.z), bf_lo(gu.w), bf_hi(gu.w)};
                const f32x4 rk0 = *(const f32x4*)(rk + c), rk1 = *(const f32x4*)(rk + c + 4), w0 = *(const f32x4*)(lnw + c), w1 = *(const f32x4*)(lnw + c + 4), b0 = *(const f32x4*)(lnb + c), b1 = *(const f32x4*)(lnb + c + 4);
                float bs = 0.f;
#pragma unroll
                for (int i = 0; i < 4; ++i) bs += rr[i] * kk[i] * rk0[i] + rr[4 + i] * kk[4 + i] * rk1[i];
                bs += __shfl_xor(bs, 1); bs += __shfl_xor(bs, 2); bs += __shfl_xor(bs, 4);
                float o[8];
#pragma unroll
                for (int i = 0; i < 4; ++i) { o[i] = (y[i] * rstd * w0[i] + b0[i] + bs * vv[i]) * gg[i]; o[4 + i] = (y[4 + i] * rstd * w1[i] + b1[i] + bs * vv[4 + i]) * gg[4 + i]; }
                *(bf16x8*)(ORP + (size_t)m * D + c) = pack8(o);
            }
        }
        SEAM(ph); ++ph;
        if (IN(ph)) for (int rep_ = 0; rep_ < DUPN(5); ++rep_) {
            pg8::Gemm g{ORP, WBR_T, MP, D, D}; pg8::StaticOrder S; S.init(MP, D, G, (int)blockIdx.x);
            EpiMerge E{8, P, H};
            pg8::gemm_phase<EpiMerge, pg8::StaticOrder, true, true>(lds, g, S, E);
            SAMPLE_TILES(ORP, WBR_T, D, D, E, (MP / 256) * (D / 256));
        }
        SEAM(ph); ++ph;
        if (IN(ph)) for (int rep_ = 0; rep_ < DUPN(6); ++rep_) {
            pg8::Gemm g{H, WOUT_T, MP, D, D}; pg8::StaticOrder S; S.init(MP, D, G, (int)blockIdx.x);
            EpiRes E{0, X, modmix + 2048};
            pg8::gemm_phase<EpiRes, pg8::StaticOrder, true, true>(lds, g, S, E);
            SAMPLE_TILES(H, WOUT_T, D, D, E, (MP / 256) * (D / 256));
        }
        SEAM(ph); ++ph;
        if (IN(ph)) for (int rep_ = 0; rep_ < DUPN(7); ++rep_) { PH_IDS();
            const float* nw = args.in[I_NORMMLP] + (size_t)l * D;
            for (int m = gw; m < M; m += NGW) {
                const float* xr = X + (size_t)m * D; const float* mo = modmlp + (size_t)row_seq(m) * MODW;
                f32x4 v[4]; float s = 0.f;
#pragma unroll
                for (int j = 0; j < 4; ++j) { v[j] = *(const f32x4*)(xr + 4 * lane + 256 * j); s += (v[j][0] * v[j][0] + v[j][1] * v[j][1]) + (v[j][2] * v[j][2] + v[j][3] * v[j][3]); }
                const float rstd = 1.0f / sqrtf(wave_sum(s) * (1.0f / D) + 1e-6f);
#pragma unroll
                for (int j = 0; j < 4; ++j) { const int c = 4 * lane + 256 * j; const f32x4 g = *(const f32x4*)(nw + c), sh = *(const f32x4*)(mo + c), sc = *(const f32x4*)(mo + 1024 + c);
                    f32x4 o;
#pragma unroll
                    for (int i = 0; i < 4; ++i) o[i] = v[j][i] * rstd * g[i] * (1.0f + sc[i]) + sh[i];
                    *(v2u*)(H + (size_t)m * D + c) = pack4(o[0], o[1], o[2], o[3]); }
            }
        }
        SEAM(ph); ++ph;
        if (IN(ph)) for (int rep_ = 0; rep_ < DUPN(8); ++rep_) {
            pg8::Gemm g{H, WFF1_T, MP, DFF, D}; pg8::StaticOrder S; S.init(MP, DFF, G, (int)blockIdx.x);
            EpiStoreBf16 E{0, P, DFF, 1};
            pg8::gemm_phase<EpiStoreBf16, pg8::StaticOrder, true, true>(lds, g, S, E);
            SAMPLE_TILES(H, WFF1_T, DFF, D, E, (MP / 256) * (DFF / 256));
        }
        SEAM(ph); ++ph;
        if (IN(ph)) for (int rep_ = 0; rep_ < DUPN(9); ++rep_) {
            pg8::Gemm g{P, WFF2_T, MP, D, DFF}; pg8::StaticOrder S; S.init(MP, D, G, (int)blockIdx.x);
            EpiRes E{0, X, modmlp + 2048};
            pg8::gemm_phase<EpiRes, pg8::StaticOrder, true, true>(lds, g, S, E);
            SAMPLE_TILES(P, WFF2_T, D, DFF, E, (MP / 256) * (D / 256));
        }
        SEAM(ph); ++ph;
    }
    if (IN(ph)) for (int rep_ = 0; rep_ < DUPN(12); ++rep_) { PH_IDS();
        const float* nw = args.in[I_NORMF];
        for (int m = gw; m < M; m += NGW) {
            float* xr = X + (size_t)m * D;
            f32x4 v[4]; float s = 0.f;
#pragma unroll
            for (int j = 0; j < 4; ++j) { v[j] = *(const f32x4*)(xr + 4 * lane + 256 * j); s += (v[j][0] * v[j][0] + v[j][1] * v[j][1]) + (v[j][2] * v[j][2] + v[j][3] * v[j][3]); }
            const float rstd = 1.0f / sqrtf(wave_sum(s) * (1.0f / D) + 1e-6f);
#pragma unroll
            for (int j = 0; j < 4; ++j) { const int c = 4 * lane + 256 * j; const f32x4 g = *(const f32x4*)(nw + c); *(f32x4*)(xr + c) = v[j] * rstd * g; }
        }
    }
#undef IN
#undef SEAM
}

constexpr int N_PHASES = 2 + DEPTH * 10 + 1;

extern "C" void kernel_launch(void* const* d_in, const int* in_sizes, int n_in, void* d_out, int out_size, void* d_ws, size_t ws_size, hipStream_t stream) {
    static int grid = 0;
    if (grid == 0) {
        if (n_in != N_IN || (size_t)out_size != O_END || ws_size < WS_END) { fprintf(stderr, "kernel_launch: shape mismatch n_in %d out %d ws %zu\n", n_in, out_size, ws_size); grid = -1; return; }
        int dev = 0, cus = 0, per_cu = 0;
        if (hipGetDevice(&dev) != hipSuccess || hipDeviceGetAttribute(&cus, hipDeviceAttributeMultiprocessorCount, dev) != hipSuccess) { grid = -1; return; }
        if (hipFuncSetAttribute((const void*)mk_fwd, hipFuncAttributeMaxDynamicSharedMemorySize, LDS_BYTES) != hipSuccess) { fprintf(stderr, "kernel_launch: hipFuncSetAttribute failed\n"); grid = -1; return; }
        if (hipOccupancyMaxActiveBlocksPerMultiprocessor(&per_cu, (const void*)mk_fwd, NTHR, LDS_BYTES) != hipSuccess || per_cu < 1) { fprintf(stderr, "kernel_launch: occupancy query says %d\n", per_cu); per_cu = 1; }
        (void)hipGetLastError();
        grid = cus * (per_cu < 1 ? per_cu : 1);
    }
    if (grid < 0) return;
    (void)hipMemsetAsync((char*)d_ws + WS_CTL, 0, CTL_ZERO_BYTES, stream);
    Args a{};
    for (int i = 0; i < N_IN; ++i) a.in[i] = (const float*)d_in[i];
    a.out = (float*)d_out; a.ws = (unsigned char*)d_ws;
#if MK_ONE_LAUNCH
    a.ph_lo = 0; a.ph_hi = N_PHASES;
    void* kargs[] = {(void*)&a};
    hipError_t e = hipLaunchCooperativeKernel((const void*)mk_fwd, dim3(grid), dim3(NTHR), kargs, LDS_BYTES, stream);
    if (e != hipSuccess) fprintf(stderr, "kernel_launch: cooperative launch failed: %s (grid %d)\n", hipGetErrorString(e), grid);
#else
    for (int p = 0; p < N_PHASES; ++p) { a.ph_lo = p; a.ph_hi = p + 1; hipLaunchKernelGGL(mk_fwd, dim3(grid), dim3(NTHR), LDS_BYTES, stream, a); }
#endif
}
```

Before: 4.914 ms.

## Restructure RWKV LoRA, pooling and value-mix into batched MFMA GEMM phases

The per-layer RWKV-7 preparation is reorganised. The decay, a and gate LoRA second stages, the pooling linear map and the value-residual mix now run as separate tiled MFMA GEMM phases with fused epilogues, instead of the earlier small-matrix code. This adds a phase per layer and new workspace buffers for pooled inputs and shifted activations. It also swaps the wave reductions to DPP plus readlane and recomputes lane ids with mbcnt to reduce register pressure. The extra phase adds one more grid barrier per layer.

```diff
diff --git a/kernel.hip b/kernel.hip
--- a/kernel.hip
+++ b/kernel.hip
@@ -5,7 +5,7 @@
 #ifndef PROBE_DUP
 #define PROBE_DUP -1
 #endif
-#define DUPN(k) ((PROBE_DUP == (k)) ? 2 : 1)
+#define DUPN(k) ((args.dup == (k)) ? 2 : 1)
 #ifndef MK_ONE_LAUNCH
 #define MK_ONE_LAUNCH 1
 #endif
@@ -37,13 +37,15 @@
 constexpr size_t WS_CTL = 0, CTL_ZERO_BYTES = 1 * MiB;
 constexpr size_t WS_MOD = 1 * MiB;
 constexpr size_t WS_SC = 14 * MiB;
+constexpr size_t WS_SH0 = 14 * MiB + 512 * 1024;
+constexpr size_t WS_PH0 = 448 * MiB;
 constexpr size_t WS_WIN = 16 * MiB;
 constexpr size_t WS_WBR = 25 * MiB;
 constexpr size_t WS_WOUT = 27 * MiB;
 constexpr size_t WS_WFF1 = 29 * MiB;
 constexpr size_t WS_WFF2 = 37 * MiB;
 constexpr size_t WS_WSM = 45 * MiB;
-constexpr size_t SM_W2 = 0, SM_A2 = 65536, SM_G2 = 131072, SM_V1 = 262144, SM_V2 = 294912, SM_PW = 327680;
+constexpr size_t SM_LORA = 0, SM_POOL = 786432, SM_V12 = 1310720;
 constexpr size_t WS_H = 48 * MiB;
 constexpr size_t WS_P = 82 * MiB;
 constexpr size_t WS_R = 227 * MiB, WS_K2 = 244 * MiB, WS_V = 261 * MiB, WS_KK = 278 * MiB, WS_B = 295 * MiB;
@@ -52,7 +54,8 @@
 constexpr size_t WS_G = 380 * MiB;
 constexpr size_t WS_VF = 397 * MiB;
 constexpr size_t WS_Y = 414 * MiB;
-constexpr size_t WS_END = 448 * MiB;
+constexpr size_t WS_POOLED = 414 * MiB, WS_XA = 431 * MiB;
+constexpr size_t WS_END = 451 * MiB;
 
 constexpr int CW_BAR = 4096;
 
@@ -64,14 +67,18 @@
 __device__ __forceinline__ float bf_hi(unsigned u) { return __builtin_bit_cast(float, u & 0xffff0000u); }
 __device__ __forceinline__ float sigmoidf_(float x) { return 1.0f / (1.0f + __expf(-x)); }
 __device__ __forceinline__ float tanhf_(float x) { return 1.0f - 2.0f / (1.0f + __expf(2.0f * x)); }
-__device__ __forceinline__ float wave_sum(float v) {
-#pragma unroll
-    for (int o = 1; o < 64; o <<= 1) v += __shfl_xor(v, o);
-    return v;
-}
-__device__ __forceinline__ int launder_tid() { int t = threadIdx.x; asm volatile("" : "+v"(t)); return t; }
 template <int CTRL> __device__ __forceinline__ float dpp_f(float x) { return __builtin_bit_cast(float, __builtin_amdgcn_update_dpp(0, __builtin_bit_cast(int, x), CTRL, 0xF, 0xF, true)); }
 __device__ __forceinline__ float row16_sum(float x) { x += dpp_f<0xB1>(x); x += dpp_f<0x4E>(x); x += dpp_f<0x141>(x); x += dpp_f<0x140>(x); return x; }
+__device__ __forceinline__ float row8_sum(float x) { x += dpp_f<0xB1>(x); x += dpp_f<0x4E>(x); x += dpp_f<0x141>(x); return x; }
+__device__ __forceinline__ float wave_sum(float v) {
+    v = row16_sum(v);
+    const float a = __builtin_bit_cast(float, __builtin_amdgcn_readlane(__builtin_bit_cast(int, v), 0)), b = __builtin_bit_cast(float, __builtin_amdgcn_readlane(__builtin_bit_cast(int, v), 16)),
+                c = __builtin_bit_cast(float, __builtin_amdgcn_readlane(__builtin_bit_cast(int, v), 32)), d = __builtin_bit_cast(float, __builtin_amdgcn_readlane(__builtin_bit_cast(int, v), 48));
+    return (a + b) + (c + d);
+}
+__device__ __forceinline__ int lane_fresh() { int t; asm volatile("v_mbcnt_lo_u32_b32 %0, -1, 0\n\tv_mbcnt_hi_u32_b32 %0, -1, %0" : "=v"(t)); return t; }
+__device__ __forceinline__ int launder_tid(int wave_u) { return wave_u * 64 + lane_fresh(); }
+__device__ __forceinline__ int lane_id_() { return lane_fresh(); }
 #define LDS_WAIT() asm volatile("s_waitcnt lgkmcnt(0)" ::: "memory")
 #define VM_WAIT() asm volatile("s_waitcnt vmcnt(0)" ::: "memory")
 
@@ -99,13 +106,12 @@
 };
 
 template <class Epi, class Sched, bool ALIGN_EPI = false, bool SP2 = false>
-__device__ __forceinline__ void gemm_phase(PG8_LAS unsigned char* lds, const Gemm g, const Sched& S, const Epi& E) {
-    const int tid = launder_tid(), wid = __builtin_amdgcn_readfirstlane(tid >> 6), lane = tid & 63, wr = wid >> 2, wc = wid & 3, fr = lane & 15, fq = lane >> 4;
+__device__ __forceinline__ void gemm_phase(PG8_LAS unsigned char* lds, const Gemm g, const Sched& S, const Epi& E, const int wave_u) {
+    const int tid = launder_tid(wave_u), wid = __builtin_amdgcn_readfirstlane(tid >> 6), lane = tid & 63, wr = wid >> 2, wc = wid & 3, fr = lane & 15, fq = lane >> 4;
     const int K = g.K, nt = K / BK;
-    unsigned voffA[2], voffB[2];
-#pragma unroll
-    for (int i = 0; i < 2; ++i) { int R, C; stage_rc(tid * 16 + i * 8192, R, C); const int Rb = (R & ~31) + perm32(R & 31);
-        voffA[i] = (unsigned)(R * K + C) * 2u; voffB[i] = (unsigned)(Rb * K + C) * 2u; }
+    unsigned voffA, voffB;
+    { int R, C; stage_rc(tid * 16, R, C); const int Rb = (R & ~31) + perm32(R & 31); voffA = (unsigned)(R * K + C) * 2u; voffB = (unsigned)(Rb * K + C) * 2u; }
+    const size_t r64step = (size_t)64 * K * 2;
     const size_t kstep = (size_t)(BK * 2);
     const size_t hstep = (size_t)HALF * K * 2;
     const size_t tstep = 2 * hstep;
@@ -114,7 +120,7 @@
 #define PG8_SA(b, h) (((b) * 2 + (h)) * HTB)
 #define PG8_SB(b, h) ((4 + (b) * 2 + (h)) * HTB)
 #define PG8_STAGE(bufoff, gbase, voff) do { _Pragma("unroll") for (int _i = 0; _i < 2; ++_i) \
-        __builtin_amdgcn_global_load_lds((const unsigned*)((const char*)(gbase) + (voff)[_i]), (PG8_LAS unsigned*)(lds + (bufoff) + ldsw + _i * 8192), 16, 0, 0); } while (0)
+        __builtin_amdgcn_global_load_lds((const unsigned*)((const char*)(gbase) + _i * r64step + (voff)), (PG8_LAS unsigned*)(lds + (bufoff) + ldsw + _i * 8192), 16, 0, 0); } while (0)
 #define PG8_LDA(dst, b, h) do { _Pragma("unroll") for (int m = 0; m < 4; ++m) _Pragma("unroll") for (int k = 0; k < 2; ++k) dst[m][k] = *(const PG8_LAS bf16x8*)(lds + PG8_SA(b, h) + aoff + m * 2048 + k * 1024); } while (0)
 #define PG8_LDB(dst, b, h) do { _Pragma("unroll") for (int n = 0; n < 2; ++n) _Pragma("unroll") for (int k = 0; k < 2; ++k) dst[n][k] = *(const PG8_LAS bf16x8*)(lds + PG8_SB(b, h) + boff + n * 2048 + k * 1024); } while (0)
 #define PG8_MMA(ai, bj, At, Bt) do { __builtin_amdgcn_s_setprio(1); _Pragma("unroll") for (int m = 0; m < 4; ++m) _Pragma("unroll") for (int n = 0; n < 2; ++n) _Pragma("unroll") for (int k = 0; k < 2; ++k) \
@@ -234,7 +240,7 @@
     }
     __device__ __forceinline__ void hook(f32x4 (&)[2][2][4][2], const pg8::Unit&, int, int, int, int) const {}
     __device__ __forceinline__ void operator()(const f32x4 (&acc)[2][2][4][2], const pg8::Unit& u, int wr, int wc, int fr, int fq) const {
-        asm volatile("" : "+v"(fr), "+v"(fq));
+        { const int ln__ = lane_fresh(); fr = ln__ & 15; fq = ln__ >> 4; }
         const int row0 = u.pm * 256 + wr * 64 + fr, col0 = u.pn * 256 + wc * 32 + 8 * fq;
 #pragma unroll
         for (int ai = 0; ai < 2; ++ai)
@@ -255,7 +261,7 @@
     float* O; const float* bmix; const float* bmlp;
     __device__ __forceinline__ void hook(f32x4 (&)[2][2][4][2], const pg8::Unit&, int, int, int, int) const {}
     __device__ __forceinline__ void operator()(const f32x4 (&acc)[2][2][4][2], const pg8::Unit& u, int wr, int wc, int fr, int fq) const {
-        asm volatile("" : "+v"(fr), "+v"(fq));
+        { const int ln__ = lane_fresh(); fr = ln__ & 15; fq = ln__ >> 4; }
         const int row0 = u.pm * 256 + wr * 64 + fr, col0 = u.pn * 256 + wc * 32 + 8 * fq;
         const int mat = (u.pn * 256) / 3072, l = mat >> 1, which = mat & 1;
         const float* bias = (which ? bmlp : bmix) + l * 3072 - mat * 3072;
@@ -283,7 +289,7 @@
     }
     __device__ __forceinline__ void hook(f32x4 (&)[2][2][4][2], const pg8::Unit&, int, int, int, int) const {}
     __device__ __forceinline__ void operator()(const f32x4 (&acc)[2][2][4][2], const pg8::Unit& u, int wr, int wc, int fr, int fq) const {
-        asm volatile("" : "+v"(fr), "+v"(fq));
+        { const int ln__ = lane_fresh(); fr = ln__ & 15; fq = ln__ >> 4; }
         const int row0 = u.pm * 256 + wr * 64 + fr, col0 = u.pn * 256 + wc * 32 + 8 * fq;
 #pragma unroll
         for (int ai = 0; ai < 2; ++ai)
@@ -317,7 +323,7 @@
         *(v4u*)(O + (size_t)row * D + col) = w;
     }
     __device__ __forceinline__ void hook(f32x4 (&acc)[2][2][4][2], const pg8::Unit& u, int wr, int wc, int fr, int fq) const {
-        asm volatile("" : "+v"(fr), "+v"(fq));
+        { const int ln__ = lane_fresh(); fr = ln__ & 15; fq = ln__ >> 4; }
         const int row0 = u.pm * 256 + wr * 64 + fr, col0 = u.pn * 256 + wc * 32 + 8 * fq;
 #pragma unroll
         for (int ai = 0; ai < 2; ++ai)
@@ -332,7 +338,7 @@
                                                   acc[ai][bj][m][1][j] *= (1.0f + __expf(-gb[4 + j])) / (1.0f + __expf(-ga[4 + j])); } } }
     }
     __device__ __forceinline__ void operator()(const f32x4 (&acc)[2][2][4][2], const pg8::Unit& u, int wr, int wc, int fr, int fq) const {
-        asm volatile("" : "+v"(fr), "+v"(fq));
+        { const int ln__ = lane_fresh(); fr = ln__ & 15; fq = ln__ >> 4; }
         const int row0 = u.pm * 256 + wr * 64 + fr, col0 = u.pn * 256 + wc * 32 + 8 * fq;
 #pragma unroll
         for (int ai = 0; ai < 2; ++ai)
@@ -349,10 +355,64 @@
     }
 };
 
+#define EPI_BIG_OPERATOR() \
+    __device__ __forceinline__ void hook(f32x4 (&)[2][2][4][2], const pg8::Unit&, int, int, int, int) const {} \
+    __device__ __forceinline__ void operator()(const f32x4 (&acc)[2][2][4][2], const pg8::Unit& u, int wr, int wc, int fr, int fq) const { \
+        { const int ln__ = lane_fresh(); fr = ln__ & 15; fq = ln__ >> 4; } \
+        const int row0 = u.pm * 256 + wr * 64 + fr, col0 = u.pn * 256 + wc * 32 + 8 * fq; \
+        _Pragma("unroll") for (int ai = 0; ai < 2; ++ai) _Pragma("unroll") for (int m = 0; m < 4; ++m) _Pragma("unroll") for (int bj = 0; bj < 2; ++bj) \
+            apply(row0 + ai * 128 + m * 16, col0 + bj * 128, acc[ai][bj][m][0], acc[ai][bj][m][1]); }
+
+__device__ __forceinline__ void unpack8(const v4u u, float (&f)[8]) { f[0] = bf_lo(u.x); f[1] = bf_hi(u.x); f[2] = bf_lo(u.y); f[3] = bf_hi(u.y); f[4] = bf_lo(u.z); f[5] = bf_hi(u.z); f[6] = bf_lo(u.w); f[7] = bf_hi(u.w); }
+__device__ __forceinline__ v4u pack8u(const float (&f)[8]) { v4u u; u.x = cvt_pk_bf16(f[0], f[1]); u.y = cvt_pk_bf16(f[2], f[3]); u.z = cvt_pk_bf16(f[4], f[5]); u.w = cvt_pk_bf16(f[6], f[7]); return u; }
+
+struct EpiLora {
+    static constexpr bool HOOK = false; int hook_t;
+    float* Wd; const bf16* KX; bf16* K2; const bf16* KK; bf16* Bb; bf16* Gb; const float* w0; const float* a0; const float* ka;
+    __device__ __forceinline__ void apply(int row, int col, f32x4 v0, f32x4 v1) const {
+        const int ty = col >> 9, c = col & 511; const size_t o = (size_t)row * MIX + c;
+        const float acc[8] = {v0[0], v0[1], v0[2], v0[3], v1[0], v1[1], v1[2], v1[3]};
+        if (ty == 0) { const f32x4 b0 = *(const f32x4*)(w0 + c), b1 = *(const f32x4*)(w0 + c + 4); f32x4 o0, o1;
+#pragma unroll
+            for (int j = 0; j < 4; ++j) { o0[j] = __expf(-0.6065306597126334f * sigmoidf_(b0[j] + acc[j])); o1[j] = __expf(-0.6065306597126334f * sigmoidf_(b1[j] + acc[4 + j])); }
+            *(f32x4*)(Wd + o) = o0; *(f32x4*)(Wd + o + 4) = o1;
+        } else if (ty == 1) { const f32x4 b0 = *(const f32x4*)(a0 + c), b1 = *(const f32x4*)(a0 + c + 4), k0 = *(const f32x4*)(ka + c), k1 = *(const f32x4*)(ka + c + 4);
+            float k[8], kk[8], k2[8], bb[8]; unpack8(*(const v4u*)(KX + o), k); unpack8(*(const v4u*)(KK + o), kk);
+#pragma unroll
+            for (int j = 0; j < 8; ++j) { const float a = sigmoidf_((j < 4 ? b0[j & 3] : b1[j & 3]) + acc[j]); k2[j] = k[j] * (1.0f + (a - 1.0f) * (j < 4 ? k0[j & 3] : k1[j & 3])); bb[j] = kk[j] * a; }
+            *(v4u*)(K2 + o) = pack8u(k2); *(v4u*)(Bb + o) = pack8u(bb);
+        } else { *(v4u*)(Gb + o) = pack8u(acc); }
+    }
+    EPI_BIG_OPERATOR()
+};
+struct EpiPool {
+    static constexpr bool HOOK = false; int hook_t;
+    bf16* ORP; const float* scale;
+    __device__ __forceinline__ void apply(int row, int col, f32x4 v0, f32x4 v1) const {
+        const f32x4 s0 = *(const f32x4*)(scale + col), s1 = *(const f32x4*)(scale + col + 4); v0 *= s0; v1 *= s1;
+        v4u w; w.x = cvt_pk_bf16(v0[0], v0[1]); w.y = cvt_pk_bf16(v0[2], v0[3]); w.z = cvt_pk_bf16(v1[0], v1[1]); w.w = cvt_pk_bf16(v1[2], v1[3]);
+        *(v4u*)(ORP + (size_t)row * D + MIX + col) = w;
+    }
+    EPI_BIG_OPERATOR()
+};
+struct EpiVmix {
+    static constexpr bool HOOK = false; int hook_t;
+    const bf16* VX; bf16* V; const bf16* VF; const float* v0p;
+    __device__ __forceinline__ void apply(int row, int col, f32x4 a0_, f32x4 a1_) const {
+        const size_t o = (size_t)row * MIX + col; const f32x4 b0 = *(const f32x4*)(v0p + col), b1 = *(const f32x4*)(v0p + col + 4);
+        const float acc[8] = {a0_[0], a0_[1], a0_[2], a0_[3], a1_[0], a1_[1], a1_[2], a1_[3]};
+        float v[8], vf[8], r[8]; unpack8(*(const v4u*)(VX + o), v); unpack8(*(const v4u*)(VF + o), vf);
+#pragma unroll
+        for (int j = 0; j < 8; ++j) r[j] = v[j] + (vf[j] - v[j]) * sigmoidf_((j < 4 ? b0[j & 3] : b1[j & 3]) + acc[j]);
+        *(v4u*)(V + o) = pack8u(r);
+    }
+    EPI_BIG_OPERATOR()
+};
+
 #define MFMA16(a, b, c) __builtin_amdgcn_mfma_f32_16x16x32_bf16((a), (b), (c), 0, 0, 0)
 template <class Epi>
-__device__ __forceinline__ void sgemm_tiles(LAS unsigned char* lds, const bf16* A, const bf16* Bt, int N, int K, const Epi& E, int t0, int tstep, int tend) {
-    const int tid = launder_tid(), wid = __builtin_amdgcn_readfirstlane(tid >> 6), lane = tid & 63, fr = lane & 15, fq = lane >> 4, wm = wid & 3, wn = wid >> 2;
+__device__ __forceinline__ void sgemm_tiles(LAS unsigned char* lds, const bf16* A, const bf16* Bt, int N, int K, const Epi& E, int t0, int tstep, int tend, const int wave_u) {
+    const int tid = launder_tid(wave_u), wid = __builtin_amdgcn_readfirstlane(tid >> 6), lane = tid & 63, fr = lane & 15, fq = lane >> 4, wm = wid & 3, wn = wid >> 2;
     int R, C; pg8::stage_rc(tid * 16, R, C);
     const int Rb = (R & ~31) + pg8::perm32(R & 31);
     const unsigned ldsw = (unsigned)wid * 1024u;
@@ -399,9 +459,9 @@
 
 struct XcdBarrier { unsigned* bar; unsigned x; volatile LAS unsigned* st; };
 
-__device__ __forceinline__ XcdBarrier xcd_barrier_post(unsigned* bar, volatile LAS unsigned* st) {
+__device__ __forceinline__ XcdBarrier xcd_barrier_post(unsigned* bar, volatile LAS unsigned* st, const int wave_u) {
     XcdBarrier b; b.bar = bar; b.x = xb_xcc_id(); b.st = st;
-    if (threadIdx.x == 0) (void)xb_add(&bar[XB_XCNT(b.x)], 1u);
+    if (wave_u == 0 && lane_id_() == 0) (void)xb_add(&bar[XB_XCNT(b.x)], 1u);
     return b;
 }
 __device__ __forceinline__ void xcd_barrier_complete(unsigned* bar, unsigned x, unsigned& nloc, unsigned& nx) {
@@ -417,10 +477,10 @@
     }
     nloc = mine > 0u ? mine : 1u; nx = cnt > 0u ? cnt : 1u;
 }
-__device__ __forceinline__ void xcd_barrier(const XcdBarrier& b) {
+__device__ __forceinline__ void xcd_barrier(const XcdBarrier& b, const int wave_u) {
     asm volatile("s_waitcnt vmcnt(0)" ::: "memory");
     __syncthreads();
-    if (threadIdx.x == 0) {
+    if (wave_u == 0 && lane_id_() == 0) {
         unsigned* bar = b.bar;
         __builtin_amdgcn_s_waitcnt(0);
         unsigned nloc = b.st[0], nx = b.st[1];
@@ -446,7 +506,7 @@
     __syncthreads();
 }
 
-struct Args { const float* in[N_IN]; float* out; unsigned char* ws; int ph_lo, ph_hi; };
+struct Args { const float* in[N_IN]; float* out; unsigned char* ws; int ph_lo, ph_hi, dup, pad; };
 
 __device__ __forceinline__ void transpose_item(const float* W, int N, bf16* WT, int ldt, int item, LAS float* scr, int lane) {
     const int nblk = N / 32, kb = item / nblk, nb = item % nblk, k0 = 64 * kb, n0 = 32 * nb;
@@ -461,32 +521,17 @@
     LDS_WAIT(); asm volatile("" ::: "memory");
 }
 
-struct PrepCtx {
-    const bf16* P; const float* sshift; const float* spool; const float* mu;
-};
-__device__ __forceinline__ void load_xl8(const PrepCtx& c, int m, int seq, int t, int col, float (&o)[8]) {
-    const v4u cu = *(const v4u*)(c.P + (size_t)m * IN_COLS + col);
-    float cur[8] = {bf_lo(cu.x), bf_hi(cu.x), bf_lo(cu.y), bf_hi(cu.y), bf_lo(cu.z), bf_hi(cu.z), bf_lo(cu.w), bf_hi(cu.w)};
-    float pv[8];
-    if (t > 0) { const v4u pu = *(const v4u*)(c.P + (size_t)(m - 1) * IN_COLS + col);
-        pv[0] = bf_lo(pu.x); pv[1] = bf_hi(pu.x); pv[2] = bf_lo(pu.y); pv[3] = bf_hi(pu.y); pv[4] = bf_lo(pu.z); pv[5] = bf_hi(pu.z); pv[6] = bf_lo(pu.w); pv[7] = bf_hi(pu.w); }
-    else if (seq >= NSEQ_P) { const float* s = c.sshift + (size_t)(seq - NSEQ_P) * RWKV_COLS + col; const f32x4 a = *(const f32x4*)s, b = *(const f32x4*)(s + 4);
-        pv[0] = a[0]; pv[1] = a[1]; pv[2] = a[2]; pv[3] = a[3]; pv[4] = b[0]; pv[5] = b[1]; pv[6] = b[2]; pv[7] = b[3]; }
-    else {
-#pragma unroll
-        for (int i = 0; i < 8; ++i) pv[i] = 0.f; }
-    const f32x4 m0 = *(const f32x4*)(c.mu + col), m1 = *(const f32x4*)(c.mu + col + 4);
+__device__ __forceinline__ void load_xl8(const bf16* prow, const bf16* pprev, const float* mu, float (&o)[8]) {
+    const v4u cu = *(const v4u*)prow, pu = *(const v4u*)pprev;
+    const f32x4 m0 = *(const f32x4*)mu, m1 = *(const f32x4*)(mu + 4);
+    const float cur[8] = {bf_lo(cu.x), bf_hi(cu.x), bf_lo(cu.y), bf_hi(cu.y), bf_lo(cu.z), bf_hi(cu.z), bf_lo(cu.w), bf_hi(cu.w)};
+    const float pv[8] = {bf_lo(pu.x), bf_hi(pu.x), bf_lo(pu.y), bf_hi(pu.y), bf_lo(pu.z), bf_hi(pu.z), bf_lo(pu.w), bf_hi(pu.w)};
 #pragma unroll
     for (int i = 0; i < 4; ++i) { o[i] = cur[i] + (pv[i] - cur[i]) * m0[i]; o[4 + i] = cur[4 + i] + (pv[4 + i] - cur[4 + i]) * m1[i]; }
 }
-__device__ __forceinline__ void load_xl4(const PrepCtx& c, int m, int seq, int t, int col, float (&o)[4]) {
-    const v2u cu = *(const v2u*)(c.P + (size_t)m * IN_COLS + col);
-    float cur[4] = {bf_lo(cu.x), bf_hi(cu.x), bf_lo(cu.y), bf_hi(cu.y)};
-    float pv[4];
-    if (t > 0) { const v2u pu = *(const v2u*)(c.P + (size_t)(m - 1) * IN_COLS + col); pv[0] = bf_lo(pu.x); pv[1] = bf_hi(pu.x); pv[2] = bf_lo(pu.y); pv[3] = bf_hi(pu.y); }
-    else if (seq >= NSEQ_P) { const f32x4 a = *(const f32x4*)(c.sshift + (size_t)(seq - NSEQ_P) * RWKV_COLS + col); pv[0] = a[0]; pv[1] = a[1]; pv[2] = a[2]; pv[3] = a[3]; }
-    else { pv[0] = pv[1] = pv[2] = pv[3] = 0.f; }
-    const f32x4 m0 = *(const f32x4*)(c.mu + col);
+__device__ __forceinline__ void load_xl4(const bf16* prow, const bf16* pprev, const float* mu, float (&o)[4]) {
+    const v2u cu = *(const v2u*)prow, pu = *(const v2u*)pprev; const f32x4 m0 = *(const f32x4*)mu;
+    const float cur[4] = {bf_lo(cu.x), bf_hi(cu.x), bf_lo(cu.y), bf_hi(cu.y)}, pv[4] = {bf_lo(pu.x), bf_hi(pu.x), bf_lo(pu.y), bf_hi(pu.y)};
 #pragma unroll
     for (int i = 0; i < 4; ++i) o[i] = cur[i] + (pv[i] - cur[i]) * m0[i];
 }
@@ -496,90 +541,106 @@
 }
 __device__ __forceinline__ v2u pack4(float a, float b, float c, float d) { v2u u; u.x = cvt_pk_bf16(a, b); u.y = cvt_pk_bf16(c, d); return u; }
 
+__device__ __forceinline__ const float* arg_in(const Args& a, int i) { asm volatile("" : "+s"(i)); return a.in[i]; }
 __global__ void __launch_bounds__(NTHR, 2) mk_fwd(Args args) {
     extern __shared__ __attribute__((aligned(16))) unsigned char lds_raw[];
     LAS unsigned char* lds = (LAS unsigned char*)lds_raw;
     const int G = gridDim.x, NGW = G * NWAVES;
-#define PH_IDS() const int tid = launder_tid(), lane = tid & 63, wave = __builtin_amdgcn_readfirstlane(tid >> 6), gw = blockIdx.x * NWAVES + wave; LAS float* scr = (LAS float*)(lds + wave * 16384); (void)lane; (void)gw; (void)scr
-    unsigned char* ws = args.ws;
-    float* out = args.out;
-    unsigned* ctl = (unsigned*)(ws + WS_CTL);
+#define PH_IDS() const int tid = launder_tid(wave_u), lane = tid & 63, wave = __builtin_amdgcn_readfirstlane(tid >> 6), gw = blockIdx.x * NWAVES + wave; LAS float* scr = (LAS float*)(lds + wave * 16384); (void)lane; (void)gw; (void)scr
+    unsigned* ctl = (unsigned*)(args.ws + WS_CTL);
     volatile LAS unsigned* MISC = (volatile LAS unsigned*)(lds + MISC_OFF);
-    for (int u = threadIdx.x; u < (LDS_BYTES - LDSCTL_OFF) / 4; u += NTHR) ((LAS unsigned*)(lds + LDSCTL_OFF))[u] = 0u;
+    const int wave_u = __builtin_amdgcn_readfirstlane((int)threadIdx.x >> 6);
+    for (int u = wave_u * 64 + lane_id_(); u < (LDS_BYTES - LDSCTL_OFF) / 4; u += NTHR) ((LAS unsigned*)(lds + LDSCTL_OFF))[u] = 0u;
     __syncthreads();
     const int lo = args.ph_lo, hi = args.ph_hi;
     XcdBarrier bar; bar.bar = ctl + CW_BAR; bar.x = 0; bar.st = nullptr;
-    if (hi - lo > 1) bar = xcd_barrier_post(ctl + CW_BAR, MISC + 8);
+    if (hi - lo > 1) bar = xcd_barrier_post(ctl + CW_BAR, MISC + 8, wave_u);
 #define IN(k) (lo <= (k) && (k) < hi)
-#define SEAM(k) do { if (IN(k) && IN((k) + 1)) xcd_barrier(bar); } while (0)
+#define SEAM(k) do { if (IN(k) && IN((k) + 1)) xcd_barrier(bar, wave_u); } while (0)
 #define SAMPLE_TILES(Abuf, Btp, N_, K_, E_, nbig) do { const int nt_ = 16 * ((N_) / 64), rem_ = (nbig) % G; int first_ = 0, cnt_ = G; if (rem_ > 0 && rem_ <= G / 2) { first_ = rem_; cnt_ = G - rem_; } \
-        if ((int)blockIdx.x >= first_) sgemm_tiles(lds, Abuf, Btp, N_, K_, E_, (int)blockIdx.x - first_, cnt_, nt_); } while (0)
-
-    float* X = out + O_Y;
-    float* MOD = (float*)(ws + WS_MOD);
-    bf16* SC = (bf16*)(ws + WS_SC);
-    bf16* H = (bf16*)(ws + WS_H);
-    bf16* P = (bf16*)(ws + WS_P);
-    bf16* Rb = (bf16*)(ws + WS_R); bf16* K2b = (bf16*)(ws + WS_K2); bf16* Vb = (bf16*)(ws + WS_V); bf16* KKb = (bf16*)(ws + WS_KK); bf16* Bb = (bf16*)(ws + WS_B);
-    float* Wd = (float*)(ws + WS_W);
-    bf16* ORP = (bf16*)(ws + WS_ORP); bf16* Gb = (bf16*)(ws + WS_G); bf16* VF = (bf16*)(ws + WS_VF);
-    float* Y = (float*)(ws + WS_Y);
-    bf16* WIN_T = (bf16*)(ws + WS_WIN); bf16* WBR_T = (bf16*)(ws + WS_WBR); bf16* WOUT_T = (bf16*)(ws + WS_WOUT); bf16* WFF1_T = (bf16*)(ws + WS_WFF1); bf16* WFF2_T = (bf16*)(ws + WS_WFF2);
-    bf16* W2T = (bf16*)(ws + WS_WSM + SM_W2); bf16* A2T = (bf16*)(ws + WS_WSM + SM_A2); bf16* G2T = (bf16*)(ws + WS_WSM + SM_G2);
-    bf16* V1T = (bf16*)(ws + WS_WSM + SM_V1); bf16* V2T = (bf16*)(ws + WS_WSM + SM_V2); bf16* PWT = (bf16*)(ws + WS_WSM + SM_PW);
-    bf16* ADA_T = P;
-
-    int ph = 0;
-    if (IN(ph)) for (int rep_ = 0; rep_ < DUPN(10); ++rep_) { PH_IDS();
+        if ((int)blockIdx.x >= first_) sgemm_tiles(lds, Abuf, Btp, N_, K_, E_, (int)blockIdx.x - first_, cnt_, nt_, wave_u); } while (0)
+
+#define PH_PTRS() unsigned char* ws = args.ws; float* out = args.out; int l = L_; asm volatile("" : "+s"(ws), "+s"(out), "+s"(l)); (void)l; \
+    float* X = out + O_Y; \
+    float* MOD = (float*)(ws + WS_MOD); \
+    bf16* SC = (bf16*)(ws + WS_SC); \
+    bf16* H = (bf16*)(ws + WS_H); \
+    bf16* P = (bf16*)(ws + WS_P); \
+    bf16* Rb = (bf16*)(ws + WS_R); bf16* K2b = (bf16*)(ws + WS_K2); bf16* Vb = (bf16*)(ws + WS_V); bf16* KKb = (bf16*)(ws + WS_KK); bf16* Bb = (bf16*)(ws + WS_B); \
+    float* Wd = (float*)(ws + WS_W); \
+    bf16* ORP = (bf16*)(ws + WS_ORP); bf16* Gb = (bf16*)(ws + WS_G); bf16* VF = (bf16*)(ws + WS_VF); \
+    float* Y = (float*)(ws + WS_Y); \
+    bf16* WIN_T = (bf16*)(ws + WS_WIN); bf16* WBR_T = (bf16*)(ws + WS_WBR); bf16* WOUT_T = (bf16*)(ws + WS_WOUT); bf16* WFF1_T = (bf16*)(ws + WS_WFF1); bf16* WFF2_T = (bf16*)(ws + WS_WFF2); \
+    bf16* WLORA_T = (bf16*)(ws + WS_WSM + SM_LORA); bf16* WPOOL_T = (bf16*)(ws + WS_WSM + SM_POOL); bf16* V12_T = (bf16*)(ws + WS_WSM + SM_V12); \
+    bf16* POOLED = (bf16*)(ws + WS_POOLED); bf16* XA = (bf16*)(ws + WS_XA); \
+    bf16* ADA_T = P; \
+    (void)X; (void)MOD; (void)SC; (void)H; (void)P; (void)Rb; (void)K2b; (void)Vb; (void)KKb; (void)Bb; (void)Wd; (void)ORP; (void)Gb; (void)VF; (void)Y; (void)WIN_T; (void)WBR_T; (void)WOUT_T; (void)WFF1_T; (void)WFF2_T; (void)WLORA_T; (void)WPOOL_T; (void)V12_T; (void)POOLED; (void)XA; (void)ADA_T
+#define ARG(i) arg_in(args, (i))
+    int ph = 0, L_ = 0;
+    if (IN(ph)) for (int rep_ = 0; rep_ < DUPN(10); ++rep_) { PH_PTRS(); PH_IDS();
         constexpr int I_ADA = (D / 64) * (3072 / 32);
         for (int it = gw; it < 8 * I_ADA; it += NGW) { const int mat = it / I_ADA, r = it % I_ADA, l = mat >> 1, which = mat & 1;
-            const float* W = (which ? args.in[I_WADAMLP] : args.in[I_WADAMIX]) + (size_t)l * D * 3072;
+            const float* W = (which ? ARG(I_WADAMLP) : ARG(I_WADAMIX)) + (size_t)l * D * 3072;
             transpose_item(W, 3072, ADA_T + (size_t)mat * 3072 * D, D, r, scr, lane); }
         for (int r = gw; r < 256; r += NGW) {
-            const float* c = r < NSEQ_P ? args.in[I_CP] + (size_t)r * D : args.in[I_CS] + (size_t)(r - NSEQ_P) * D;
+            const float* c = r < NSEQ_P ? ARG(I_CP) + (size_t)r * D : ARG(I_CS) + (size_t)(r - NSEQ_P) * D;
 #pragma unroll
             for (int j = 0; j < 4; ++j) { f32x4 v = (f32x4){0.f, 0.f, 0.f, 0.f}; if (r < NSEQ) v = *(const f32x4*)(c + 4 * lane + 256 * j);
 #pragma unroll
                 for (int i = 0; i < 4; ++i) v[i] = v[i] * sigmoidf_(v[i]);
                 *(v2u*)(SC + (size_t)r * D + 4 * lane + 256 * j) = pack4(v[0], v[1], v[2], v[3]); } }
         for (int m = gw; m < M; m += NGW) {
-            const float* src = m < MP ? args.in[I_XP] + (size_t)m * D : args.in[I_XS] + (size_t)(m - MP) * D;
+            const float* src = m < MP ? ARG(I_XP) + (size_t)m * D : ARG(I_XS) + (size_t)(m - MP) * D;
 #pragma unroll
             for (int j = 0; j < 4; ++j) *(f32x4*)(X + (size_t)m * D + 4 * lane + 256 * j) = *(const f32x4*)(src + 4 * lane + 256 * j); }
     }
     SEAM(ph); ++ph;
-    if (IN(ph)) for (int rep_ = 0; rep_ < DUPN(11); ++rep_) {
+    if (IN(ph)) for (int rep_ = 0; rep_ < DUPN(11); ++rep_) { PH_PTRS();
         pg8::Gemm g{SC, ADA_T, 256, MODW, D}; pg8::StaticOrder S; S.init(256, MODW, G, (int)blockIdx.x);
-        EpiMod E{0, MOD, args.in[I_BADAMIX], args.in[I_BADAMLP]};
-        pg8::gemm_phase<EpiMod, pg8::StaticOrder, true, true>(lds, g, S, E);
+        EpiMod E{0, MOD, ARG(I_BADAMIX), ARG(I_BADAMLP)};
+        pg8::gemm_phase<EpiMod, pg8::StaticOrder, true, true>(lds, g, S, E, wave_u);
     }
     SEAM(ph); ++ph;
 
-    for (int l = 0; l < DEPTH; ++l) {
-        const float* modmix = MOD + (size_t)(2 * l) * 3072;
-        const float* modmlp = MOD + (size_t)(2 * l + 1) * 3072;
-        if (IN(ph)) for (int rep_ = 0; rep_ < DUPN(0); ++rep_) { PH_IDS();
+    for (L_ = 0; L_ < DEPTH; ++L_) {
+#define modmix (MOD + (size_t)(2 * l) * 3072)
+#define modmlp (MOD + (size_t)(2 * l + 1) * 3072)
+        if (IN(ph)) for (int rep_ = 0; rep_ < DUPN(0); ++rep_) { PH_PTRS(); PH_IDS();
             constexpr int N_IN_ = (D / 64) * (IN_COLS / 32), N_BR = (MIX / 64) * (D / 32), N_OUT = (D / 64) * (D / 32), N_F1 = (D / 64) * (DFF / 32), N_F2 = (DFF / 64) * (D / 32);
-            constexpr int N_W2 = 1 * 16, N_G2 = 2 * 16, N_V1 = 8 * 1, N_PW = 4 * (2 * 4);
-            constexpr int TOT = N_IN_ + 2 * N_BR + N_OUT + N_F1 + N_F2 + 2 * N_W2 + N_G2 + N_V1 + N_PW;
+            constexpr int TOT = N_IN_ + 2 * N_BR + N_OUT + N_F1 + N_F2;
             for (int it = gw; it < TOT; it += NGW) { int r = it;
-                if (r < N_IN_) { transpose_item(args.in[I_WIN] + (size_t)l * D * IN_COLS, IN_COLS, WIN_T, D, r, scr, lane); continue; } r -= N_IN_;
-                if (r < N_BR) { transpose_item(args.in[I_WBRR] + (size_t)l * MIX * D, D, WBR_T, D, r, scr, lane); continue; } r -= N_BR;
-                if (r < N_BR) { transpose_item(args.in[I_WBRP] + (size_t)l * POOLW * D, D, WBR_T + MIX, D, r, scr, lane); continue; } r -= N_BR;
-                if (r < N_OUT) { transpose_item(args.in[I_WOUT] + (size_t)l * D * D, D, WOUT_T, D, r, scr, lane); continue; } r -= N_OUT;
-                if (r < N_F1) { transpose_item(args.in[I_WFF1] + (size_t)l * D * DFF, DFF, WFF1_T, D, r, scr, lane); continue; } r -= N_F1;
-                if (r < N_F2) { transpose_item(args.in[I_WFF2] + (size_t)l * DFF * D, D, WFF2_T, DFF, r, scr, lane); continue; } r -= N_F2;
-                if (r < N_W2) { transpose_item(args.in[I_W2] + (size_t)l * 64 * MIX, MIX, W2T, 64, r, scr, lane); continue; } r -= N_W2;
-                if (r < N_W2) { transpose_item(args.in[I_A2] + (size_t)l * 64 * MIX, MIX, A2T, 64, r, scr, lane); continue; } r -= N_W2;
-                if (r < N_G2) { transpose_item(args.in[I_G2] + (size_t)l * 128 * MIX, MIX, G2T, 128, r, scr, lane); continue; } r -= N_G2;
-                if (r < N_V1) { if (l > 0) transpose_item(args.in[I_V1] + (size_t)(l - 1) * MIX * 32, 32, V1T, MIX, r, scr, lane); continue; } r -= N_V1;
-                { const int gi = r / 8; transpose_item(args.in[I_POOLW] + ((size_t)l * 4 + gi) * PGRP * PGRP, PGRP, PWT + (size_t)gi * PGRP * PGRP, PGRP, r % 8, scr, lane); }
+                if (r < N_IN_) { transpose_item(ARG(I_WIN) + (size_t)l * D * IN_COLS, IN_COLS, WIN_T, D, r, scr, lane); continue; } r -= N_IN_;
+                if (r < N_BR) { transpose_item(ARG(I_WBRR) + (size_t)l * MIX * D, D, WBR_T, D, r, scr, lane); continue; } r -= N_BR;
+                if (r < N_BR) { transpose_item(ARG(I_WBRP) + (size_t)l * POOLW * D, D, WBR_T + MIX, D, r, scr, lane); continue; } r -= N_BR;
+                if (r < N_OUT) { transpose_item(ARG(I_WOUT) + (size_t)l * D * D, D, WOUT_T, D, r, scr, lane); continue; } r -= N_OUT;
+                if (r < N_F1) { transpose_item(ARG(I_WFF1) + (size_t)l * D * DFF, DFF, WFF1_T, D, r, scr, lane); continue; } r -= N_F1;
+                transpose_item(ARG(I_WFF2) + (size_t)l * DFF * D, D, WFF2_T, DFF, r, scr, lane);
             }
-            if (l > 0) {
-                const float* v2 = args.in[I_V2] + (size_t)(l - 1) * 32 * MIX;
-                for (int e = blockIdx.x * NTHR + tid; e < 32 * MIX; e += G * NTHR) { const int n = e >> 5, k = e & 31; V2T[e] = (bf16)(cvt_pk_bf16(v2[(size_t)k * MIX + n], 0.f) & 0xffffu); }
+            {
+                const float* w2 = ARG(I_W2) + (size_t)l * 64 * MIX; const float* a2 = ARG(I_A2) + (size_t)l * 64 * MIX; const float* g2 = ARG(I_G2) + (size_t)l * 128 * MIX;
+                const float* pw = ARG(I_POOLW) + (size_t)l * 4 * PGRP * PGRP;
+                const int gt = blockIdx.x * NTHR + tid, GT = G * NTHR;
+                for (int e = gt; e < 1536 * 256; e += GT) { const int n = e >> 8, k = e & 255, ty = n >> 9, nn = n & 511; float v = 0.f;
+                    if (ty == 0) { if (k < 64) v = w2[(size_t)k * MIX + nn]; } else if (ty == 1) { if (k >= 64 && k < 128) v = a2[(size_t)(k - 64) * MIX + nn]; } else { if (k >= 128) v = g2[(size_t)(k - 128) * MIX + nn]; }
+                    WLORA_T[e] = (bf16)(cvt_pk_bf16(v, 0.f) & 0xffffu); }
+                for (int e = gt; e < 512 * 512; e += GT) { const int d = e >> 9, k = e & 511, g = d >> 7; float v = 0.f;
+                    if ((k >> 7) == g) v = pw[((size_t)g * PGRP + (k & 127)) * PGRP + (d & 127)];
+                    WPOOL_T[e] = (bf16)(cvt_pk_bf16(v, 0.f) & 0xffffu); }
+                if (l > 0) { const float* v1 = ARG(I_V1) + (size_t)(l - 1) * MIX * 32; const float* v2 = ARG(I_V2) + (size_t)(l - 1) * 32 * MIX;
+                    for (int e = gt; e < 512 * 512; e += GT) { const int n = e >> 9, k = e & 511; float acc = 0.f;
+#pragma unroll 8
+                        for (int j = 0; j < 32; ++j) acc += v1[(size_t)k * 32 + j] * v2[(size_t)j * MIX + n];
+                        V12_T[e] = (bf16)(cvt_pk_bf16(acc, 0.f) & 0xffffu); } }
             }
-            const float* nw = args.in[I_NORMMIX] + (size_t)l * D;
+            {
+                bf16* SH0 = (bf16*)(ws + WS_SH0); bf16* PH0 = (bf16*)(ws + WS_PH0);
+                const float* ss = ARG(I_SSHIFT) + (size_t)l * NSEQ_S * RWKV_COLS; const float* sp = ARG(I_SPOOL) + (size_t)l * NSEQ_S * PBUF * POOLW;
+                for (int e = blockIdx.x * NTHR + tid; e < NSEQ * RWKV_COLS / 2; e += G * NTHR) { const int e2 = 2 * e - NSEQ_P * RWKV_COLS;
+                    *(unsigned*)(SH0 + 2 * e) = e2 >= 0 ? cvt_pk_bf16(ss[e2], ss[e2 + 1]) : 0u; }
+                for (int e = blockIdx.x * NTHR + tid; e < NSEQ * PBUF * POOLW / 2; e += G * NTHR) { const int e2 = 2 * e - NSEQ_P * PBUF * POOLW;
+                    *(unsigned*)(PH0 + 2 * e) = e2 >= 0 ? cvt_pk_bf16(sp[e2], sp[e2 + 1]) : 0u; }
+            }
+            const float* nw = ARG(I_NORMMIX) + (size_t)l * D;
             for (int m = gw; m < M; m += NGW) {
                 const float* xr = X + (size_t)m * D; const float* mo = modmix + (size_t)row_seq(m) * MODW;
                 f32x4 v[4]; float s = 0.f;
@@ -595,158 +656,85 @@
             }
         }
         SEAM(ph); ++ph;
-        if (IN(ph)) for (int rep_ = 0; rep_ < DUPN(1); ++rep_) {
+        if (IN(ph)) for (int rep_ = 0; rep_ < DUPN(1); ++rep_) { PH_PTRS();
             pg8::Gemm g{H, WIN_T, MP, IN_COLS, D}; pg8::StaticOrder S; S.init(MP, IN_COLS, G, (int)blockIdx.x);
             EpiStoreBf16 E{0, P, IN_COLS, 0};
-            pg8::gemm_phase<EpiStoreBf16, pg8::StaticOrder, true, true>(lds, g, S, E);
+            pg8::gemm_phase<EpiStoreBf16, pg8::StaticOrder, true, true>(lds, g, S, E, wave_u);
             SAMPLE_TILES(H, WIN_T, IN_COLS, D, E, (MP / 256) * (IN_COLS / 256));
         }
         SEAM(ph); ++ph;
-        if (IN(ph)) for (int rep_ = 0; rep_ < DUPN(2); ++rep_) { PH_IDS();
-            PrepCtx pc; pc.P = P; pc.sshift = args.in[I_SSHIFT] + (size_t)l * NSEQ_S * RWKV_COLS; pc.spool = args.in[I_SPOOL] + (size_t)l * NSEQ_S * PBUF * POOLW; pc.mu = args.in[I_MU] + (size_t)l * RWKV_COLS;
-            const float* w0 = args.in[I_W0] + (size_t)l * MIX; const float* a0 = args.in[I_A0] + (size_t)l * MIX;
-            const float* kkw = args.in[I_KK] + (size_t)l * MIX; const float* kaw = args.in[I_KA] + (size_t)l * MIX;
-            const float* v0 = l > 0 ? args.in[I_V0] + (size_t)(l - 1) * MIX : nullptr;
-            const float* pscale = args.in[I_POOLS] + (size_t)l * POOLW;
-            constexpr int NTILE = M / 16, NTASK = 6 * NTILE + NSEQ;
-            for (int task = gw; task < NTASK; task += NGW) {
-                int ln_ = lane; asm volatile("" : "+v"(ln_));
-                const int tok = ln_ & 15, q = ln_ >> 4;
-                if (task >= 6 * NTILE) {
-                    const int seq = task - 6 * NTILE;
-                    if (seq < NSEQ_P) {
-                        const int mlast = seq * T_P + T_P - 1;
-                        float* so = out + O_SHP + ((size_t)l * NSEQ_P + seq) * RWKV_COLS;
-                        for (int c = lane; c < RWKV_COLS; c += 64) so[c] = bf_lo((unsigned)P[(size_t)mlast * IN_COLS + c]);
-                        float* po = out + O_POP + ((size_t)l * NSEQ_P + seq) * PBUF * POOLW;
-                        for (int e = lane; e < PBUF * POOLW; e += 64) { const int i = e >> 9, c = e & 511; po[e] = bf_lo((unsigned)P[(size_t)(mlast - 14 + i) * IN_COLS + C_PP + c]); }
-                    } else {
-                        const int b = seq - NSEQ_P, mfirst = MP + b * T_S;
-                        float* so = out + O_SHS + ((size_t)l * NSEQ_S + b) * RWKV_COLS;
-                        for (int c = lane; c < RWKV_COLS; c += 64) so[c] = bf_lo((unsigned)P[(size_t)(mfirst + T_S - 1) * IN_COLS + c]);
-                        float* po = out + O_POS + ((size_t)l * NSEQ_S + b) * PBUF * POOLW; const float* sp = pc.spool + (size_t)b * PBUF * POOLW;
-                        for (int e = lane; e < PBUF * POOLW; e += 64) { const int i = e >> 9, c = e & 511;
-                            po[e] = i < 7 ? sp[(size_t)(8 + i) * POOLW + c] : bf_lo((unsigned)P[(size_t)(mfirst + i - 7) * IN_COLS + C_PP + c]); }
-                    }
-                    continue;
-                }
-                const int type = task / NTILE, tile = task % NTILE, m = tile * 16 + tok, seq = row_seq(m), t = row_t(m);
-                if (type == 0) {
-#pragma unroll 2
-                    for (int cb = q; cb < 64; cb += 4) { float x[8]; load_xl8(pc, m, seq, t, C_R + 8 * cb, x);
-                        *(bf16x8*)(Rb + (size_t)m * MIX + 8 * cb) = pack8(x); }
-                    if (l == 0)
-#pragma unroll 2
-                    for (int cb = q; cb < 64; cb += 4) { float x[8]; load_xl8(pc, m, seq, t, C_V + 8 * cb, x); const bf16x8 pk = pack8(x);
-                        *(bf16x8*)(Vb + (size_t)m * MIX + 8 * cb) = pk; *(bf16x8*)(VF + (size_t)m * MIX + 8 * cb) = pk; }
-                } else if (type == 1) {
-                    bf16x8 af[2];
-#pragma unroll
-                    for (int ks = 0; ks < 2; ++ks) { float x[8]; load_xl8(pc, m, seq, t, C_XW + 32 * ks + 8 * q, x);
-#pragma unroll
-                        for (int i = 0; i < 8; ++i) x[i] = tanhf_(x[i]);
-                        af[ks] = pack8(x); }
-#pragma unroll 2
-                    for (int nt = 0; nt < 32; ++nt) { f32x4 acc = (f32x4){0.f, 0.f, 0.f, 0.f};
-#pragma unroll
-                        for (int ks = 0; ks < 2; ++ks) { const bf16x8 wf = *(const bf16x8*)(W2T + (size_t)(16 * nt + tok) * 64 + 32 * ks + 8 * q); acc = MFMA16(wf, af[ks], acc); }
-                        const int c = 16 * nt + 4 * q; const f32x4 w0v = *(const f32x4*)(w0 + c); f32x4 o;
-#pragma unroll
-                        for (int r = 0; r < 4; ++r) o[r] = __expf(-0.6065306597126334f * sigmoidf_(w0v[r] + acc[r]));
-                        *(f32x4*)(Wd + (size_t)m * MIX + c) = o; }
-                } else if (type == 2) {
-                    bf16x8 af[2];
-#pragma unroll
-                    for (int ks = 0; ks < 2; ++ks) { float x[8]; load_xl8(pc, m, seq, t, C_XA + 32 * ks + 8 * q, x); af[ks] = pack8(x); }
-#pragma unroll 1
-                    for (int hh = 0; hh < NH; ++hh) {
-                        float kv[4][4], av[4][4], kkv[4][4]; float ss = 0.f;
-#pragma unroll
-                        for (int n4 = 0; n4 < 4; ++n4) { const int nt = 4 * hh + n4; f32x4 acc = (f32x4){0.f, 0.f, 0.f, 0.f};
-#pragma unroll
-                            for (int ks = 0; ks < 2; ++ks) { const bf16x8 wf = *(const bf16x8*)(A2T + (size_t)(16 * nt + tok) * 64 + 32 * ks + 8 * q); acc = MFMA16(wf, af[ks], acc); }
-                            const int c = 16 * nt + 4 * q; const f32x4 a0v = *(const f32x4*)(a0 + c), kkwv = *(const f32x4*)(kkw + c);
-                            load_xl4(pc, m, seq, t, C_K + c, kv[n4]);
-#pragma unroll
-                            for (int r = 0; r < 4; ++r) { av[n4][r] = sigmoidf_(a0v[r] + acc[r]); kkv[n4][r] = kv[n4][r] * kkwv[r]; ss += kkv[n4][r] * kkv[n4][r]; } }
-                        ss += __shfl_xor(ss, 16); ss += __shfl_xor(ss, 32);
-                        const float rn = 1.0f / sqrtf(ss + 1e-12f);
-#pragma unroll
-                        for (int n4 = 0; n4 < 4; ++n4) { const int c = 16 * (4 * hh + n4) + 4 * q; const f32x4 kav = *(const f32x4*)(kaw + c);
-                            float k2[4], kn[4], bb[4];
-#pragma unroll
-                            for (int r = 0; r < 4; ++r) { kn[r] = kkv[n4][r] * rn; k2[r] = kv[n4][r] * (1.0f + (av[n4][r] - 1.0f) * kav[r]); bb[r] = kn[r] * av[n4][r]; }
-                            *(v2u*)(K2b + (size_t)m * MIX + c) = pack4(k2[0], k2[1], k2[2], k2[3]);
-                            *(v2u*)(KKb + (size_t)m * MIX + c) = pack4(kn[0], kn[1], kn[2], kn[3]);
-                            *(v2u*)(Bb + (size_t)m * MIX + c) = pack4(bb[0], bb[1], bb[2], bb[3]); }
-                    }
-                } else if (type == 3) {
-                    bf16x8 af[4];
-#pragma unroll
-                    for (int ks = 0; ks < 4; ++ks) { float x[8]; load_xl8(pc, m, seq, t, C_XG + 32 * ks + 8 * q, x);
-#pragma unroll
-                        for (int i = 0; i < 8; ++i) x[i] = sigmoidf_(x[i]);
-                        af[ks] = pack8(x); }
-#pragma unroll 2
-                    for (int nt = 0; nt < 32; ++nt) { f32x4 acc = (f32x4){0.f, 0.f, 0.f, 0.f};
-#pragma unroll
-                        for (int ks = 0; ks < 4; ++ks) { const bf16x8 wf = *(const bf16x8*)(G2T + (size_t)(16 * nt + tok) * 128 + 32 * ks + 8 * q); acc = MFMA16(wf, af[ks], acc); }
-                        *(v2u*)(Gb + (size_t)m * MIX + 16 * nt + 4 * q) = pack4(acc[0], acc[1], acc[2], acc[3]); }
-                } else if (type == 4) {
-                    if (l > 0) {
-                        f32x4 a1[2] = {(f32x4){0.f, 0.f, 0.f, 0.f}, (f32x4){0.f, 0.f, 0.f, 0.f}};
-#pragma unroll 2
-                        for (int ks = 0; ks < 16; ++ks) { float x[8]; load_xl8(pc, m, seq, t, C_V + 32 * ks + 8 * q, x); const bf16x8 af = pack8(x);
-#pragma unroll
-                            for (int nt = 0; nt < 2; ++nt) { const bf16x8 wf = *(const bf16x8*)(V1T + (size_t)(16 * nt + tok) * MIX + 32 * ks + 8 * q); a1[nt] = MFMA16(wf, af, a1[nt]); } }
-                        float tt[8] = {a1[0][0], a1[0][1], a1[0][2], a1[0][3], a1[1][0], a1[1][1], a1[1][2], a1[1][3]};
-                        const bf16x8 tf = pack8(tt);
-#pragma unroll 2
-                        for (int nt = 0; nt < 32; ++nt) {
-                            const v2u wa = *(const v2u*)(V2T + (size_t)(16 * nt + tok) * 32 + 4 * q), wb = *(const v2u*)(V2T + (size_t)(16 * nt + tok) * 32 + 16 + 4 * q);
-                            v4u wu; wu.x = wa.x; wu.y = wa.y; wu.z = wb.x; wu.w = wb.y;
-                            const f32x4 acc = MFMA16(__builtin_bit_cast(bf16x8, wu), tf, ((f32x4){0.f, 0.f, 0.f, 0.f}));
-                            const int c = 16 * nt + 4 * q; float vv[4]; load_xl4(pc, m, seq, t, C_V + c, vv);
-                            const f32x4 v0v = *(const f32x4*)(v0 + c); const v2u vfu = *(const v2u*)(VF + (size_t)m * MIX + c);
-                            const float vf[4] = {bf_lo(vfu.x), bf_hi(vfu.x), bf_lo(vfu.y), bf_hi(vfu.y)}; float o[4];
-#pragma unroll
-                            for (int r = 0; r < 4; ++r) o[r] = vv[r] + (vf[r] - vv[r]) * sigmoidf_(v0v[r] + acc[r]);
-                            *(v2u*)(Vb + (size_t)m * MIX + c) = pack4(o[0], o[1], o[2], o[3]); }
-                    }
+        if (IN(ph)) for (int rep_ = 0; rep_ < DUPN(2); ++rep_) { PH_PTRS(); PH_IDS();
+            const float* spool = ARG(I_SPOOL) + (size_t)l * NSEQ_S * PBUF * POOLW; const float* mu = ARG(I_MU) + (size_t)l * RWKV_COLS; const float* kkw = ARG(I_KK) + (size_t)l * MIX;
+            const bf16* SH0 = (const bf16*)(ws + WS_SH0); const bf16* PH0 = (const bf16*)(ws + WS_PH0);
+            for (int idx = blockIdx.x * NTHR + tid; idx < NSEQ * (RWKV_COLS / 4 + PBUF * POOLW / 4); idx += G * NTHR) {
+                if (idx < NSEQ * (RWKV_COLS / 4)) {
+                    const int seq = idx / (RWKV_COLS / 4), c = 4 * (idx % (RWKV_COLS / 4));
+                    const int mlast = seq < NSEQ_P ? seq * T_P + T_P - 1 : MP + (seq - NSEQ_P) * T_S + T_S - 1;
+                    const v2u u = *(const v2u*)(P + (size_t)mlast * IN_COLS + c);
+                    float* so = seq < NSEQ_P ? out + O_SHP + ((size_t)l * NSEQ_P + seq) * RWKV_COLS + c : out + O_SHS + ((size_t)l * NSEQ_S + (seq - NSEQ_P)) * RWKV_COLS + c;
+                    *(f32x4*)so = (f32x4){bf_lo(u.x), bf_hi(u.x), bf_lo(u.y), bf_hi(u.y)};
                 } else {
-#pragma unroll 1
-                    for (int gi = 0; gi < 4; ++gi) { const int win = 2 << gi; bf16x8 af[4];
-#pragma unroll
-                        for (int ks = 0; ks < 4; ++ks) { const int c = PGRP * gi + 32 * ks + 8 * q; float sum[8], cur[8];
-                            __builtin_amdgcn_sched_barrier(0);
-#pragma unroll
-                            for (int i = 0; i < 8; ++i) { sum[i] = 0.f; cur[i] = 0.f; }
-#pragma unroll 2
-                            for (int i = 0; i < win; ++i) { const int tt = t - i; float x[8];
-                                if (tt >= 0) { const v4u u = *(const v4u*)(P + (size_t)(m - i) * IN_COLS + C_PP + c);
-                                    x[0] = bf_lo(u.x); x[1] = bf_hi(u.x); x[2] = bf_lo(u.y); x[3] = bf_hi(u.y); x[4] = bf_lo(u.z); x[5] = bf_hi(u.z); x[6] = bf_lo(u.w); x[7] = bf_hi(u.w); }
-                                else if (seq >= NSEQ_P) { const float* s = pc.spool + ((size_t)(seq - NSEQ_P) * PBUF + (PBUF + tt)) * POOLW + c; const f32x4 a = *(const f32x4*)s, b = *(const f32x4*)(s + 4);
-                                    x[0] = a[0]; x[1] = a[1]; x[2] = a[2]; x[3] = a[3]; x[4] = b[0]; x[5] = b[1]; x[6] = b[2]; x[7] = b[3]; }
-                                else {
-#pragma unroll
-                                    for (int j = 0; j < 8; ++j) x[j] = 0.f; }
-#pragma unroll
-                                for (int j = 0; j < 8; ++j) { sum[j] += x[j]; if (i == 0) cur[j] = x[j]; } }
-                            const float inv = 1.0f / (float)((seq < NSEQ_P && t + 1 < win) ? t + 1 : win);
-#pragma unroll
-                            for (int j = 0; j < 8; ++j) sum[j] = sum[j] * inv - cur[j];
-                            af[ks] = pack8(sum); }
-#pragma unroll 2
-                        for (int nt = 0; nt < 8; ++nt) { f32x4 acc = (f32x4){0.f, 0.f, 0.f, 0.f};
-#pragma unroll
-                            for (int ks = 0; ks < 4; ++ks) { const bf16x8 wf = *(const bf16x8*)(PWT + ((size_t)gi * PGRP + 16 * nt + tok) * PGRP + 32 * ks + 8 * q); acc = MFMA16(wf, af[ks], acc); }
-                            const int d = PGRP * gi + 16 * nt + 4 * q; const f32x4 sc = *(const f32x4*)(pscale + d);
-                            *(v2u*)(ORP + (size_t)m * D + MIX + d) = pack4(acc[0] * sc[0], acc[1] * sc[1], acc[2] * sc[2], acc[3] * sc[3]); } }
+                    const int r = idx - NSEQ * (RWKV_COLS / 4), seq = r / (PBUF * POOLW / 4), rem = r % (PBUF * POOLW / 4), i = rem / (POOLW / 4), c = 4 * (rem % (POOLW / 4));
+                    f32x4 v;
+                    if (seq >= NSEQ_P && i < 7) v = *(const f32x4*)(spool + ((size_t)(seq - NSEQ_P) * PBUF + 8 + i) * POOLW + c);
+                    else { const int row = seq < NSEQ_P ? seq * T_P + T_P - 15 + i : MP + (seq - NSEQ_P) * T_S + i - 7;
+                        const v2u u = *(const v2u*)(P + (size_t)row * IN_COLS + C_PP + c); v = (f32x4){bf_lo(u.x), bf_hi(u.x), bf_lo(u.y), bf_hi(u.y)}; }
+                    float* po = seq < NSEQ_P ? out + O_POP + (((size_t)l * NSEQ_P + seq) * PBUF + i) * POOLW + c : out + O_POS + (((size_t)l * NSEQ_S + (seq - NSEQ_P)) * PBUF + i) * POOLW + c;
+                    *(f32x4*)po = v;
                 }
             }
-        }
-        SEAM(ph); ++ph;
-        if (IN(ph)) for (int rep_ = 0; rep_ < DUPN(3); ++rep_) { PH_IDS();
+            for (int m = gw; m < M; m += NGW) {
+                const int seq = row_seq(m), t = row_t(m);
+                const bf16* prow = P + (size_t)m * IN_COLS; const bf16* pprev = t > 0 ? prow - IN_COLS : SH0 + (size_t)seq * RWKV_COLS;
+                const int c8 = 8 * lane; const size_t o = (size_t)m * MIX + c8;
+                float xr[8], xk[8], xv[8];
+                load_xl8(prow + C_R + c8, pprev + C_R + c8, mu + C_R + c8, xr);
+                load_xl8(prow + C_K + c8, pprev + C_K + c8, mu + C_K + c8, xk);
+                load_xl8(prow + C_V + c8, pprev + C_V + c8, mu + C_V + c8, xv);
+                *(v4u*)(Rb + o) = pack8u(xr); *(v4u*)(H + (size_t)M * MIX + o) = pack8u(xk);
+                { const v4u pv = pack8u(xv); if (l == 0) { *(v4u*)(Vb + o) = pv; *(v4u*)(VF + o) = pv; } else *(v4u*)(H + o) = pv; }
+                { const f32x4 w0_ = *(const f32x4*)(kkw + c8), w1_ = *(const f32x4*)(kkw + c8 + 4); float kk[8]; float ss = 0.f;
+#pragma unroll
+                  for (int j = 0; j < 8; ++j) { kk[j] = xk[j] * (j < 4 ? w0_[j & 3] : w1_[j & 3]); ss += kk[j] * kk[j]; }
+                  ss = row8_sum(ss);
+                  const float rn = 1.0f / sqrtf(ss + 1e-12f);
+#pragma unroll
+                  for (int j = 0; j < 8; ++j) kk[j] *= rn;
+                  *(v4u*)(KKb + o) = pack8u(kk); }
+                if (lane < 32) { float xx[8]; load_xl8(prow + C_XW + c8, pprev + C_XW + c8, mu + C_XW + c8, xx);
+#pragma unroll
+                    for (int j = 0; j < 8; ++j) xx[j] = lane < 8 ? tanhf_(xx[j]) : (lane < 16 ? xx[j] : sigmoidf_(xx[j]));
+                    *(v4u*)(XA + (size_t)m * 256 + c8) = pack8u(xx); }
+                { const int win = 2 << (lane >> 4); float sum[8], cur[8];
+                  unpack8(*(const v4u*)(prow + C_PP + c8), cur);
+#pragma unroll
+                  for (int j = 0; j < 8; ++j) sum[j] = cur[j];
+#pragma unroll 5
+                  for (int i = 1; i < 16; ++i) { if (i < win) { const int tt = t - i;
+                      const bf16* src = tt >= 0 ? prow - (size_t)i * IN_COLS + C_PP + c8 : PH0 + ((size_t)seq * PBUF + (PBUF + tt)) * POOLW + c8;
+                      float x[8]; unpack8(*(const v4u*)src, x);
+#pragma unroll
+                      for (int j = 0; j < 8; ++j) sum[j] += x[j]; } }
+                  const float inv = 1.0f / (float)((seq < NSEQ_P && t + 1 < win) ? t + 1 : win);
+#pragma unroll
+                  for (int j = 0; j < 8; ++j) sum[j] = sum[j] * inv - cur[j];
+                  *(v4u*)(POOLED + o) = pack8u(sum); }
+            }
+        }
+        SEAM(ph); ++ph;
+        if (IN(ph)) for (int rep_ = 0; rep_ < DUPN(13); ++rep_) { PH_PTRS();
+            { pg8::Gemm g{XA, WLORA_T, M, 1536, 256}; pg8::StaticOrder S; S.init(M, 1536, G, (int)blockIdx.x);
+              EpiLora E{0, Wd, H + (size_t)M * MIX, K2b, KKb, Bb, Gb, ARG(I_W0) + (size_t)l * MIX, ARG(I_A0) + (size_t)l * MIX, ARG(I_KA) + (size_t)l * MIX};
+              pg8::gemm_phase<EpiLora, pg8::StaticOrder, true, true>(lds, g, S, E, wave_u); }
+            { pg8::Gemm g{POOLED, WPOOL_T, M, 512, 512}; pg8::StaticOrder S; S.init(M, 512, G, (int)((blockIdx.x + 104) % G));
+              EpiPool E{0, ORP, ARG(I_POOLS) + (size_t)l * POOLW};
+              pg8::gemm_phase<EpiPool, pg8::StaticOrder, true, true>(lds, g, S, E, wave_u); }
+            if (l > 0) { pg8::Gemm g{H, V12_T, M, 512, 512}; pg8::StaticOrder S; S.init(M, 512, G, (int)((blockIdx.x + 224) % G));
+              EpiVmix E{0, H, Vb, VF, ARG(I_V0) + (size_t)(l - 1) * MIX};
+              pg8::gemm_phase<EpiVmix, pg8::StaticOrder, true, true>(lds, g, S, E, wave_u); }
+        }
+        SEAM(ph); ++ph;
+        if (IN(ph)) for (int rep_ = 0; rep_ < DUPN(3); ++rep_) { PH_PTRS(); PH_IDS();
             constexpr int SB_F = 5 * 1024 + 256 + 4096;
             LAS float* lbase = (LAS float*)lds;
             constexpr int NITEM = NSEQ * NH * 4;
@@ -759,7 +747,7 @@
                 const int CH = T < 16 ? T : 16, nch = T / CH;
                 const int vg = 16 * qtr + lrow;
                 f32x4 S = (f32x4){0.f, 0.f, 0.f, 0.f};
-                if (!is_ld && seq >= NSEQ_P) S = *(const f32x4*)(args.in[I_SWKV] + ((((size_t)l * NSEQ_S + (seq - NSEQ_P)) * NH + hh) * HS + vg) * HS + 4 * kq);
+                if (!is_ld && seq >= NSEQ_P) S = *(const f32x4*)(ARG(I_SWKV) + ((((size_t)l * NSEQ_S + (seq - NSEQ_P)) * NH + hh) * HS + vg) * HS + 4 * kq);
                 f32x4 pw = (f32x4){0.f, 0.f, 0.f, 0.f}; v2u pkk = (v2u){0u, 0u}, pb = pkk, pk = pkk, pr = pkk; unsigned short pv = 0;
                 const bool sact = is_ld && js < CH;
 #define SCAN_LOAD(c0) do { if (sact) { const size_t mm = (size_t)(mbase + (c0) + js) * MIX + 64 * hh; pw = *(const f32x4*)(Wd + mm + jk); pkk = *(const v2u*)(KKb + mm + jk); pb = *(const v2u*)(Bb + mm + jk); \
@@ -834,8 +822,8 @@
 #undef SCAN_YOUT
         }
         SEAM(ph); ++ph;
-        if (IN(ph)) for (int rep_ = 0; rep_ < DUPN(4); ++rep_) { PH_IDS();
-            const float* lnw = args.in[I_LNW] + (size_t)l * MIX; const float* lnb = args.in[I_LNB] + (size_t)l * MIX; const float* rk = args.in[I_RK] + (size_t)l * MIX;
+        if (IN(ph)) for (int rep_ = 0; rep_ < DUPN(4); ++rep_) { PH_PTRS(); PH_IDS();
+            const float* lnw = ARG(I_LNW) + (size_t)l * MIX; const float* lnb = ARG(I_LNB) + (size_t)l * MIX; const float* rk = ARG(I_RK) + (size_t)l * MIX;
             const int c = 8 * lane;
             for (int m = gw; m < M; m += NGW) {
                 const f32x4 y0 = *(const f32x4*)(Y + (size_t)m * MIX + c), y1 = *(const f32x4*)(Y + (size_t)m * MIX + c + 4);
@@ -843,11 +831,11 @@
                 float s = 0.f;
 #pragma unroll
                 for (int i = 0; i < 8; ++i) s += y[i];
-                s += __shfl_xor(s, 1); s += __shfl_xor(s, 2); s += __shfl_xor(s, 4);
+                s = row8_sum(s);
                 const float mean = s * (1.0f / 64.0f); float q2 = 0.f;
 #pragma unroll
                 for (int i = 0; i < 8; ++i) { y[i] -= mean; q2 += y[i] * y[i]; }
-                q2 += __shfl_xor(q2, 1); q2 += __shfl_xor(q2, 2); q2 += __shfl_xor(q2, 4);
+                q2 = row8_sum(q2);
                 const float rstd = 1.0f / sqrtf(q2 * (1.0f / 64.0f) + 64e-5f);
                 const v4u ru = *(const v4u*)(Rb + (size_t)m * MIX + c), ku = *(const v4u*)(K2b + (size_t)m * MIX + c), vu = *(const v4u*)(Vb + (size_t)m * MIX + c), gu = *(const v4u*)(Gb + (size_t)m * MIX + c);
                 const float rr[8] = {bf_lo(ru.x), bf_hi(ru.x), bf_lo(ru.y), bf_hi(ru.y), bf_lo(ru.z), bf_hi(ru.z), bf_lo(ru.w), bf_hi(ru.w)};
@@ -858,7 +846,7 @@
                 float bs = 0.f;
 #pragma unroll
                 for (int i = 0; i < 4; ++i) bs += rr[i] * kk[i] * rk0[i] + rr[4 + i] * kk[4 + i] * rk1[i];
-                bs += __shfl_xor(bs, 1); bs += __shfl_xor(bs, 2); bs += __shfl_xor(bs, 4);
+                bs = row8_sum(bs);
                 float o[8];
 #pragma unroll
                 for (int i = 0; i < 4; ++i) { o[i] = (y[i] * rstd * w0[i] + b0[i] + bs * vv[i]) * gg[i]; o[4 + i] = (y[4 + i] * rstd * w1[i] + b1[i] + bs * vv[4 + i]) * gg[4 + i]; }
@@ -866,22 +854,22 @@
             }
         }
         SEAM(ph); ++ph;
-        if (IN(ph)) for (int rep_ = 0; rep_ < DUPN(5); ++rep_) {
+        if (IN(ph)) for (int rep_ = 0; rep_ < DUPN(5); ++rep_) { PH_PTRS();
             pg8::Gemm g{ORP, WBR_T, MP, D, D}; pg8::StaticOrder S; S.init(MP, D, G, (int)blockIdx.x);
             EpiMerge E{8, P, H};
-            pg8::gemm_phase<EpiMerge, pg8::StaticOrder, true, true>(lds, g, S, E);
+            pg8::gemm_phase<EpiMerge, pg8::StaticOrder, true, true>(lds, g, S, E, wave_u);
             SAMPLE_TILES(ORP, WBR_T, D, D, E, (MP / 256) * (D / 256));
         }
         SEAM(ph); ++ph;
-        if (IN(ph)) for (int rep_ = 0; rep_ < DUPN(6); ++rep_) {
+        if (IN(ph)) for (int rep_ = 0; rep_ < DUPN(6); ++rep_) { PH_PTRS();
             pg8::Gemm g{H, WOUT_T, MP, D, D}; pg8::StaticOrder S; S.init(MP, D, G, (int)blockIdx.x);
             EpiRes E{0, X, modmix + 2048};
-            pg8::gemm_phase<EpiRes, pg8::StaticOrder, true, true>(lds, g, S, E);
+            pg8::gemm_phase<EpiRes, pg8::StaticOrder, true, true>(lds, g, S, E, wave_u);
             SAMPLE_TILES(H, WOUT_T, D, D, E, (MP / 256) * (D / 256));
         }
         SEAM(ph); ++ph;
-        if (IN(ph)) for (int rep_ = 0; rep_ < DUPN(7); ++rep_) { PH_IDS();
-            const float* nw = args.in[I_NORMMLP] + (size_t)l * D;
+        if (IN(ph)) for (int rep_ = 0; rep_ < DUPN(7); ++rep_) { PH_PTRS(); PH_IDS();
+            const float* nw = ARG(I_NORMMLP) + (size_t)l * D;
             for (int m = gw; m < M; m += NGW) {
                 const float* xr = X + (size_t)m * D; const float* mo = modmlp + (size_t)row_seq(m) * MODW;
                 f32x4 v[4]; float s = 0.f;
@@ -897,23 +885,23 @@
             }
         }
         SEAM(ph); ++ph;
-        if (IN(ph)) for (int rep_ = 0; rep_ < DUPN(8); ++rep_) {
+        if (IN(ph)) for (int rep_ = 0; rep_ < DUPN(8); ++rep_) { PH_PTRS();
             pg8::Gemm g{H, WFF1_T, MP, DFF, D}; pg8::StaticOrder S; S.init(MP, DFF, G, (int)blockIdx.x);
             EpiStoreBf16 E{0, P, DFF, 1};
-            pg8::gemm_phase<EpiStoreBf16, pg8::StaticOrder, true, true>(lds, g, S, E);
+            pg8::gemm_phase<EpiStoreBf16, pg8::StaticOrder, true, true>(lds, g, S, E, wave_u);
             SAMPLE_TILES(H, WFF1_T, DFF, D, E, (MP / 256) * (DFF / 256));
         }
         SEAM(ph); ++ph;
-        if (IN(ph)) for (int rep_ = 0; rep_ < DUPN(9); ++rep_) {
+        if (IN(ph)) for (int rep_ = 0; rep_ < DUPN(9); ++rep_) { PH_PTRS();
             pg8::Gemm g{P, WFF2_T, MP, D, DFF}; pg8::StaticOrder S; S.init(MP, D, G, (int)blockIdx.x);
             EpiRes E{0, X, modmlp + 2048};
-            pg8::gemm_phase<EpiRes, pg8::StaticOrder, true, true>(lds, g, S, E);
+            pg8::gemm_phase<EpiRes, pg8::StaticOrder, true, true>(lds, g, S, E, wave_u);
             SAMPLE_TILES(P, WFF2_T, D, DFF, E, (MP / 256) * (D / 256));
         }
         SEAM(ph); ++ph;
     }
-    if (IN(ph)) for (int rep_ = 0; rep_ < DUPN(12); ++rep_) { PH_IDS();
-        const float* nw = args.in[I_NORMF];
+    if (IN(ph)) for (int rep_ = 0; rep_ < DUPN(12); ++rep_) { PH_PTRS(); PH_IDS();
+        const float* nw = ARG(I_NORMF);
         for (int m = gw; m < M; m += NGW) {
             float* xr = X + (size_t)m * D;
             f32x4 v[4]; float s = 0.f;
@@ -928,7 +916,7 @@
 #undef SEAM
 }
 
-constexpr int N_PHASES = 2 + DEPTH * 10 + 1;
+constexpr int N_PHASES = 2 + DEPTH * 11 + 1;
 
 extern "C" void kernel_launch(void* const* d_in, const int* in_sizes, int n_in, void* d_out, int out_size, void* d_ws, size_t ws_size, hipStream_t stream) {
     static int grid = 0;
@@ -945,7 +933,7 @@
     (void)hipMemsetAsync((char*)d_ws + WS_CTL, 0, CTL_ZERO_BYTES, stream);
     Args a{};
     for (int i = 0; i < N_IN; ++i) a.in[i] = (const float*)d_in[i];
-    a.out = (float*)d_out; a.ws = (unsigned char*)d_ws;
+    a.out = (float*)d_out; a.ws = (unsigned char*)d_ws; a.dup = PROBE_DUP;
 #if MK_ONE_LAUNCH
     a.ph_lo = 0; a.ph_hi = N_PHASES;
     void* kargs[] = {(void*)&a};
```

New measurement: 4.866 ms. Within noise of the previous version (-1.0%).
